# Kernel tuning notes

Hardware: AMD Instinct MI355X
Metric: run time of the kernel (lower is better)

The kernel has to match this reference:

```python
"""Hybrid diffusion / flow-matching backbone: DEPTH interleaved layers over latent tokens with an un-noised context prefix.

Layer i uses token mixer (i mod 2): 0 = multi-head latent attention (low-rank KV, decoupled 2-D axial rotary key),
1 = multi-scale centred pooling mixer (PoolFormer style). Every layer is followed by a PEER product-key expert FFN.
Each sub-layer: h = x*(1+scale)+shift (adaLN from SiLU(c) or SiLU(c_ctx)), x <- LayerNorm(alpha*x + gate*sublayer(h)).

Inputs:  x (BATCH, SEQ, D_MODEL), c (BATCH, D_MODEL), ctx (BATCH, CTX_LEN, D_MODEL), c_ctx (D_MODEL,), plus weights.
Output:  latent stream (BATCH, SEQ, D_MODEL).
"""
import jax, jax.numpy as jnp
from jax import lax

D_MODEL = 1024
BATCH = 2
SEQ = 8192
DEPTH = 4

GRID_W = 64
CTX_LEN = 256
N_MIXERS = 2
N_MLA_LAYERS = (DEPTH + N_MIXERS - 1) // N_MIXERS
N_POOL_LAYERS = DEPTH // N_MIXERS
MLA_HEADS = 8
QK_NOPE_DIM = 128
QK_ROPE_DIM = 64
V_HEAD_DIM = 128
Q_LORA_RANK = 384
KV_LORA_RANK = 256
MLA_IN_DIM = Q_LORA_RANK + KV_LORA_RANK + QK_ROPE_DIM
ROPE_THETA = 10000.0
Q_BLOCK = 128
POOL_WINDOWS = (2, 4, 8, 16)
N_POOL_GROUPS = 4
POOL_GROUP_DIM = D_MODEL // N_POOL_GROUPS
PEER_HEADS = 8
PEER_N_KEYS = 128
PEER_N_EXPERTS = PEER_N_KEYS * PEER_N_KEYS
PEER_QUERY_DIM = 256
PEER_HALF = PEER_QUERY_DIM // 2
PEER_TOPK = 16
PEER_BLOCK = 128
LN_EPS = 1e-5
RMS_EPS = 1e-6
DEEPNORM_ALPHA = (2.0 * DEPTH) ** 0.25
DEEPNORM_BETA = (8.0 * DEPTH) ** -0.25
N_MOD = 6


def _layernorm(x, g, b):
    xf = x.astype(jnp.float32)
    mu = jnp.mean(xf, axis=-1, keepdims=True)
    var = jnp.mean(jnp.square(xf - mu), axis=-1, keepdims=True)
    return ((xf - mu) * lax.rsqrt(var + LN_EPS) * g + b).astype(x.dtype)


def _rmsnorm(x, g):
    xf = x.astype(jnp.float32)
    return (xf * lax.rsqrt(jnp.mean(jnp.square(xf), axis=-1, keepdims=True) + RMS_EPS) * g).astype(x.dtype)


def _axial_rope_tables(n_tokens):
    rows_n = n_tokens // GRID_W
    row = jnp.repeat(jnp.arange(rows_n), GRID_W).astype(jnp.float32)
    col = jnp.tile(jnp.arange(GRID_W), rows_n).astype(jnp.float32)
    n_freq = QK_ROPE_DIM // 4
    freqs = ROPE_THETA ** (-jnp.arange(n_freq, dtype=jnp.float32) / n_freq)
    ang = jnp.concatenate([row[:, None] * freqs, col[:, None] * freqs], axis=-1)
    return jnp.cos(ang), jnp.sin(ang)


def _apply_rope(x, cos, sin):
    half = x.shape[-1] // 2
    xf = x.astype(jnp.float32)
    x1, x2 = xf[..., :half], xf[..., half:]
    return jnp.concatenate([x1 * cos - x2 * sin, x1 * sin + x2 * cos], axis=-1).astype(x.dtype)


def _block_attention(q, k, v):
    b, s, h, dk = q.shape
    scale = dk ** -0.5
    qb = q.reshape(b, s // Q_BLOCK, Q_BLOCK, h, dk).transpose(1, 0, 2, 3, 4)

    def one(qblk):
        sc = jnp.einsum('bqhd,bkhd->bhqk', qblk, k, preferred_element_type=jnp.float32) * scale
        p = jax.nn.softmax(sc, axis=-1).astype(v.dtype)
        return jnp.einsum('bhqk,bkhd->bqhd', p, v)

    o = lax.map(one, qb)
    return o.transpose(1, 0, 2, 3, 4).reshape(b, s, h * v.shape[-1])


def _mla_qkv(h, rope, w_in, q_norm_g, kv_norm_g, w_uq, w_ukv, with_queries):
    b, l, _ = h.shape
    z = h @ w_in
    c_q = z[..., :Q_LORA_RANK]
    c_kv = z[..., Q_LORA_RANK:Q_LORA_RANK + KV_LORA_RANK]
    k_rope = z[..., Q_LORA_RANK + KV_LORA_RANK:]
    kv = (_rmsnorm(c_kv, kv_norm_g) @ w_ukv).reshape(b, l, MLA_HEADS, QK_NOPE_DIM + V_HEAD_DIM)
    k_nope, v = kv[..., :QK_NOPE_DIM], kv[..., QK_NOPE_DIM:]
    if rope is not None:
        cos, sin = rope
        k_rope = _apply_rope(k_rope, cos, sin)
    k = jnp.concatenate([k_nope, jnp.broadcast_to(k_rope[:, :, None, :], (b, l, MLA_HEADS, QK_ROPE_DIM))], axis=-1)
    if not with_queries:
        return None, k, v
    q = (_rmsnorm(c_q, q_norm_g) @ w_uq).reshape(b, l, MLA_HEADS, QK_NOPE_DIM + QK_ROPE_DIM)
    q_nope, q_rope = q[..., :QK_NOPE_DIM], q[..., QK_NOPE_DIM:]
    if rope is not None:
        q_rope = _apply_rope(q_rope, cos[:, None, :], sin[:, None, :])
    return jnp.concatenate([q_nope, q_rope], axis=-1), k, v


def _centred_mean_minus_self(x, window):
    b, l, ch = x.shape
    xf = x.astype(jnp.float32)
    cs = jnp.concatenate([jnp.zeros((b, 1, ch), jnp.float32), jnp.cumsum(xf, axis=1)], axis=1)
    t = jnp.arange(l)
    lo = jnp.clip(t - window // 2, 0, l)
    hi = jnp.clip(t + window // 2, 0, l)
    tot = jnp.take(cs, hi, axis=1) - jnp.take(cs, lo, axis=1)
    cnt = (hi - lo).astype(jnp.float32)[None, :, None]
    return (tot / cnt - xf).astype(x.dtype)


def _pool_mixer(h, w_in, w_grp, scale, w_out):
    b, l, _ = h.shape
    zg = (h @ w_in).reshape(b, l, N_POOL_GROUPS, POOL_GROUP_DIM)
    pooled = jnp.stack([_centred_mean_minus_self(zg[:, :, g], POOL_WINDOWS[g]) for g in range(N_POOL_GROUPS)], axis=2)
    y = jnp.einsum('blgc,gcd->blgd', pooled, w_grp).reshape(b, l, D_MODEL) * scale
    return y @ w_out


def _peer(h, w_q, k1, k2, u_tab, v_tab):
    b, l, d = h.shape
    q = (h @ w_q).reshape(b, l, PEER_HEADS, 2, PEER_HALF)
    s1 = jnp.einsum('blhc,hnc->blhn', q[..., 0, :], k1, preferred_element_type=jnp.float32)
    s2 = jnp.einsum('blhc,hnc->blhn', q[..., 1, :], k2, preferred_element_type=jnp.float32)
    v1, i1 = lax.top_k(s1, PEER_TOPK)
    v2, i2 = lax.top_k(s2, PEER_TOPK)
    cand_s = (v1[..., :, None] + v2[..., None, :]).reshape(b, l, PEER_HEADS, PEER_TOPK * PEER_TOPK)
    cand_i = (i1[..., :, None] * PEER_N_KEYS + i2[..., None, :]).reshape(b, l, PEER_HEADS, PEER_TOPK * PEER_TOPK)
    top_s, pos = lax.top_k(cand_s, PEER_TOPK)
    idx = jnp.take_along_axis(cand_i, pos, axis=-1)
    g = jax.nn.softmax(top_s, axis=-1).astype(h.dtype)
    n_blk = (b * l) // PEER_BLOCK
    n_sel = PEER_HEADS * PEER_TOPK
    hb = h.reshape(n_blk, PEER_BLOCK, d)
    ib = idx.reshape(n_blk, PEER_BLOCK, n_sel)
    gb = g.reshape(n_blk, PEER_BLOCK, n_sel)

    def one(args):
        hx, ix, gx = args
        u = jnp.take(u_tab, ix, axis=0)
        a = jax.nn.gelu(jnp.einsum('ted,td->te', u, hx), approximate=False)
        vv = jnp.take(v_tab, ix, axis=0)
        return jnp.einsum('te,ted->td', gx * a, vv)

    return lax.map(one, (hb, ib, gb)).reshape(b, l, d)


def _post_norm(x, y, gate, g, b):
    return _layernorm(DEEPNORM_ALPHA * x + gate * y, g, b)


def setup_inputs(seed: int = 0) -> dict:
    key = jax.random.key(seed)
    ks = jax.random.split(key, 24)
    nrm = lambda k, shp, s: jax.random.normal(k, shp, jnp.float32) * s
    D = D_MODEL
    return {
        "x": nrm(ks[0], (BATCH, SEQ, D), 1.0),
        "c": nrm(ks[1], (BATCH, D), 1.0),
        "ctx": nrm(ks[2], (BATCH, CTX_LEN, D), 1.0),
        "c_ctx": nrm(ks[3], (D,), 1.0),
        "w_mod": nrm(ks[4], (DEPTH, D, N_MOD * D), 0.5 * D ** -0.5),
        "b_mod": nrm(ks[5], (DEPTH, N_MOD * D), 0.02),
        "ln_g": 1.0 + nrm(ks[6], (DEPTH, 2, D), 0.05),
        "ln_b": nrm(ks[7], (DEPTH, 2, D), 0.02),
        "mla_w_in": nrm(ks[8], (N_MLA_LAYERS, D, MLA_IN_DIM), D ** -0.5),
        "mla_q_norm": 1.0 + nrm(ks[9], (N_MLA_LAYERS, Q_LORA_RANK), 0.05),
        "mla_kv_norm": 1.0 + nrm(ks[10], (N_MLA_LAYERS, KV_LORA_RANK), 0.05),
        "mla_w_uq": nrm(ks[11], (N_MLA_LAYERS, Q_LORA_RANK, MLA_HEADS * (QK_NOPE_DIM + QK_ROPE_DIM)), Q_LORA_RANK ** -0.5),
        "mla_w_ukv": nrm(ks[12], (N_MLA_LAYERS, KV_LORA_RANK, MLA_HEADS * (QK_NOPE_DIM + V_HEAD_DIM)), KV_LORA_RANK ** -0.5),
        "mla_w_o": nrm(ks[13], (N_MLA_LAYERS, MLA_HEADS * V_HEAD_DIM, D), DEEPNORM_BETA * (MLA_HEADS * V_HEAD_DIM) ** -0.5),
        "pool_w_in": nrm(ks[14], (N_POOL_LAYERS, D, D), D ** -0.5),
        "pool_w_grp": nrm(ks[15], (N_POOL_LAYERS, N_POOL_GROUPS, POOL_GROUP_DIM, POOL_GROUP_DIM), POOL_GROUP_DIM ** -0.5),
        "pool_scale": 1.0 + nrm(ks[16], (N_POOL_LAYERS, D), 0.1),
        "pool_w_out": nrm(ks[17], (N_POOL_LAYERS, D, D), DEEPNORM_BETA * D ** -0.5),
        "peer_w_q": nrm(ks[18], (DEPTH, D, PEER_HEADS * PEER_QUERY_DIM), D ** -0.5),
        "peer_k1": nrm(ks[19], (DEPTH, PEER_HEADS, PEER_N_KEYS, PEER_HALF), PEER_HALF ** -0.5),
        "peer_k2": nrm(ks[20], (DEPTH, PEER_HEADS, PEER_N_KEYS, PEER_HALF), PEER_HALF ** -0.5),
        "peer_u": nrm(ks[21], (DEPTH, PEER_N_EXPERTS, D), D ** -0.5),
        "peer_v": nrm(ks[22], (DEPTH, PEER_N_EXPERTS, D), DEEPNORM_BETA),
    }


def reference(x, c, ctx, c_ctx, w_mod, b_mod, ln_g, ln_b, mla_w_in, mla_q_norm, mla_kv_norm, mla_w_uq, mla_w_ukv, mla_w_o,
              pool_w_in, pool_w_grp, pool_scale, pool_w_out, peer_w_q, peer_k1, peer_k2, peer_u, peer_v):
    b, s, _ = x.shape
    rope = _axial_rope_tables(s)
    silu_c = jax.nn.silu(c)
    silu_ctx = jax.nn.silu(c_ctx)
    for i in range(DEPTH):
        mixer = i % N_MIXERS
        j = i // N_MIXERS
        ctx_needed = any(k % N_MIXERS == 0 for k in range(i + 1, DEPTH))
        ml = (silu_c @ w_mod[i] + b_mod[i])[:, None, :]
        mc = silu_ctx @ w_mod[i] + b_mod[i]
        sh1, sc1, g1, sh2, sc2, g2 = jnp.split(ml, N_MOD, axis=-1)
        csh1, csc1, cg1, csh2, csc2, cg2 = jnp.split(mc, N_MOD, axis=-1)
        hx = x * (1.0 + sc1) + sh1
        hc = ctx * (1.0 + csc1) + csh1
        if mixer == 0:
            w = (mla_w_in[j], mla_q_norm[j], mla_kv_norm[j], mla_w_uq[j], mla_w_ukv[j])
            q, k, v = _mla_qkv(hx, rope, *w, True)
            qc, kc, vc = _mla_qkv(hc, None, *w, ctx_needed)
            y = _block_attention(q, jnp.concatenate([k, kc], axis=1), jnp.concatenate([v, vc], axis=1)) @ mla_w_o[j]
            if ctx_needed:
                yc = _block_attention(qc, kc, vc) @ mla_w_o[j]
        else:
            w = (pool_w_in[j], pool_w_grp[j], pool_scale[j], pool_w_out[j])
            y = _pool_mixer(hx, *w)
            if ctx_needed:
                yc = _pool_mixer(hc, *w)
        pw = (peer_w_q[i], peer_k1[i], peer_k2[i], peer_u[i], peer_v[i])
        x = _post_norm(x, y, g1, ln_g[i, 0], ln_b[i, 0])
        x = _post_norm(x, _peer(x * (1.0 + sc2) + sh2, *pw), g2, ln_g[i, 1], ln_b[i, 1])
        if ctx_needed:
            ctx = _post_norm(ctx, yc, cg1, ln_g[i, 0], ln_b[i, 0])
            ctx = _post_norm(ctx, _peer(ctx * (1.0 + csc2) + csh2, *pw), cg2, ln_g[i, 1], ln_b[i, 1])
    return x
```

## Files before the change

### kernel.hip

```cpp
#include <hip/hip_runtime.h>
#include <hip/hip_cooperative_groups.h>
#include <cstdio>
#include <cstdint>
#include <cstring>
namespace cg = cooperative_groups;

#ifndef MK_ONE_LAUNCH
#define MK_ONE_LAUNCH 1
#endif

#ifndef PROBE_PH
#define PROBE_PH -1
#endif
#ifndef PROBE_N
#define PROBE_N 0
#endif
#ifndef PROBE_MODE
#define PROBE_MODE 0
#endif
#define DEV __device__ __forceinline__
#define PHASE __device__ __forceinline__
typedef _Float16 hf;
typedef _Float16 h2v __attribute__((ext_vector_type(2)));
typedef _Float16 h4v __attribute__((ext_vector_type(4)));
typedef _Float16 h8v __attribute__((ext_vector_type(8)));
typedef short s4v __attribute__((ext_vector_type(4)));
typedef float f4v __attribute__((ext_vector_type(4)));
typedef float f16v __attribute__((ext_vector_type(16)));
typedef unsigned u4v __attribute__((ext_vector_type(4)));
typedef int i4v __attribute__((ext_vector_type(4)));
typedef float f2v __attribute__((ext_vector_type(2)));

constexpr int DM = 1024, NB = 2, SEQ = 8192, DEPTH = 4, CTXL = 256;
constexpr int NTOK = NB * SEQ;
constexpr int NCTX = NB * CTXL;
constexpr int MALL = NTOK + NCTX;
constexpr int TKV = SEQ + CTXL;
constexpr int NH = 8, DK = 192, DV = 128;
constexpr int NEXP = 16384;
constexpr float ALPHA = 1.681792830507429f;
constexpr float LN_EPS = 1e-5f, RMS_EPS = 1e-6f;
constexpr int NTHR = 512;

constexpr size_t al256(size_t x) { return (x + 255) & ~(size_t)255; }
constexpr size_t OFF_BAR = 0;
constexpr size_t OFF_MOD = 16384;
constexpr size_t OFF_ROPE = OFF_MOD + al256((size_t)4 * 3 * 6144 * 4);
constexpr size_t OFF_X = OFF_ROPE + (size_t)2 * 8192 * 32 * 4;
constexpr size_t SZ_A32 = (size_t)MALL * 1024 * 4, SZ_A16 = (size_t)MALL * 1024 * 2;
constexpr size_t OFF_H = OFF_X + SZ_A32;
constexpr size_t OFF_Z = OFF_H + SZ_A16;
constexpr size_t OFF_ATT = OFF_Z + SZ_A16;
constexpr size_t OFF_Y = OFF_ATT + SZ_A16;
constexpr size_t OFF_PQ = OFF_Y + SZ_A16;
constexpr size_t OFF_Q = OFF_PQ + 2 * SZ_A16;
constexpr size_t OFF_QC = OFF_Q + (size_t)NB * NH * SEQ * DK * 2;
constexpr size_t OFF_K = OFF_QC + (size_t)NB * NH * CTXL * DK * 2;
constexpr size_t OFF_KR = OFF_K + (size_t)NB * NH * TKV * 128 * 2;
constexpr size_t OFF_V = OFF_KR + (size_t)NB * TKV * 64 * 2;
constexpr size_t OFF_IDX = OFF_V + (size_t)NB * NH * TKV * DV * 2;
constexpr size_t OFF_G = OFF_IDX + (size_t)MALL * 128 * 4;
constexpr size_t OFF_WIN = OFF_G + (size_t)MALL * 128 * 4;
constexpr size_t OFF_WUQ = OFF_WIN + (size_t)2 * 768 * 1024 * 2;
constexpr size_t OFF_WUKV = OFF_WUQ + (size_t)2 * 1536 * 384 * 2;
constexpr size_t OFF_WO = OFF_WUKV + (size_t)2 * 2048 * 256 * 2;
constexpr size_t OFF_PWIN = OFF_WO + (size_t)2 * 1024 * 1024 * 2;
constexpr size_t OFF_PGRP = OFF_PWIN + (size_t)2 * 1024 * 1024 * 2;
constexpr size_t OFF_PWOUT = OFF_PGRP + (size_t)2 * 1024 * 256 * 2;
constexpr size_t OFF_PEERWQ = OFF_PWOUT + (size_t)2 * 1024 * 1024 * 2;
constexpr size_t OFF_K1 = OFF_PEERWQ + (size_t)4 * 2048 * 1024 * 2;
constexpr size_t OFF_K2 = OFF_K1 + (size_t)4 * 8 * 128 * 128 * 2;
constexpr size_t OFF_U8 = OFF_K2 + (size_t)4 * 8 * 128 * 128 * 2;
constexpr size_t OFF_V8 = OFF_U8 + (size_t)4 * NEXP * 1024;
constexpr size_t OFF_SU = OFF_V8 + (size_t)4 * NEXP * 1024;
constexpr size_t OFF_SV = OFF_SU + (size_t)4 * NEXP * 4;
constexpr size_t OFF_PD = OFF_SV + (size_t)4 * NEXP * 4;
constexpr size_t OFF_W = OFF_PD + (size_t)8 * MALL * 128 * 4;
constexpr size_t OFF_RSSP = OFF_W + (size_t)MALL * 128 * 4;
constexpr size_t WS_END = OFF_RSSP + (size_t)MALL * 8 * 4;

struct TJob { const float* src; hf* dst; const float* gs; int K, N, Npad, tile0; };
constexpr int NJOBS = 28;
struct Params {
  const float* in[23];
  float* out;
  char* ws;
  TJob jobs[NJOBS];
  int njobs, ntiles, pad0, pad1;
};
typedef const __attribute__((address_space(4))) Params* PP;
enum { I_X = 0, I_C, I_CTX, I_CCTX, I_WMOD, I_BMOD, I_LNG, I_LNB, I_MWIN, I_MQN, I_MKVN, I_MWUQ, I_MWUKV, I_MWO, I_PWIN, I_PGRP, I_PSCALE, I_PWOUT, I_EWQ, I_EK1, I_EK2, I_EU, I_EV };

DEV int get_tid() { int t = __builtin_amdgcn_workitem_id_x(); asm volatile("" : "+v"(t)); return t; }
DEV int crow(int r, int hi) { return (r & 3) + 8 * (r >> 2) + 4 * hi; }
DEV float wave_sum(float v) {
#pragma unroll
  for (int o = 32; o > 0; o >>= 1) v += __shfl_xor(v, o);
  return v;
}
DEV float dot8(h8v a, h8v b, float c) {
  const h2v* pa = (const h2v*)&a; const h2v* pb = (const h2v*)&b;
#pragma unroll
  for (int i = 0; i < 4; ++i) c = __builtin_amdgcn_fdot2(pa[i], pb[i], c, false);
  return c;
}
DEV float silu(float x) { return x / (1.f + __expf(-x)); }

constexpr int G_BM = 256, G_BN = 128, G_BK = 64;
constexpr int LDS_A_BYTES = G_BM * G_BK * 2, LDS_B_BYTES = G_BN * G_BK * 2;
constexpr int G_STAGES = 3;
constexpr int LDS_RS_OFF = G_STAGES * (LDS_A_BYTES + LDS_B_BYTES);
constexpr int NQL = 0;
constexpr int LDS_ATT = 3 * 16384 + 3 * 24576 + 2048 + 8 * NQL * 1024, LDS_GEMM = LDS_RS_OFF + 2048;
constexpr int LDS_TOTAL = LDS_ATT > LDS_GEMM ? LDS_ATT : LDS_GEMM;
DEV int swz(int row, int ch) { return row * 128 + ((ch ^ ((row >> 1) & 7)) << 4); }
DEV void glds16(const hf* src, char* lds_dst) { __builtin_amdgcn_global_load_lds((const unsigned*)src, (unsigned __attribute__((address_space(3)))*)lds_dst, 16, 0, 0); }


DEV h4v pack4(float a, float b, float c, float d) { h4v t; t[0] = (hf)a; t[1] = (hf)b; t[2] = (hf)c; t[3] = (hf)d; return t; }
struct EpiStore {
  hf* out; int ldo; const float* cscale;
  DEV void operator()(const f16v (&acc)[2][2], int m0, int n0, int wr, int wc, int r32, int hi, float*, char* stage) const {
    const int cb = n0 + wc * 64 + 4 * hi, lane = r32 + 32 * hi;
    f4v cs[2][4];
#pragma unroll
    for (int ni = 0; ni < 2; ++ni)
#pragma unroll
      for (int g = 0; g < 4; ++g) { cs[ni][g] = (f4v){1.f, 1.f, 1.f, 1.f}; if (cscale) cs[ni][g] = *(const f4v*)(cscale + cb + ni * 32 + g * 8); }
#pragma unroll
    for (int mi = 0; mi < 2; ++mi) {
#pragma unroll
      for (int ni = 0; ni < 2; ++ni)
#pragma unroll
        for (int g = 0; g < 4; ++g)
          *(h4v*)(stage + r32 * 144 + (ni * 32 + g * 8 + 4 * hi) * 2) = pack4(acc[ni][mi][4 * g] * cs[ni][g][0], acc[ni][mi][4 * g + 1] * cs[ni][g][1], acc[ni][mi][4 * g + 2] * cs[ni][g][2], acc[ni][mi][4 * g + 3] * cs[ni][g][3]);
      asm volatile("s_waitcnt lgkmcnt(0)" ::: "memory");
      hf* dst = out + (size_t)(m0 + wr * 64 + mi * 32 + (lane >> 3)) * ldo + n0 + wc * 64 + (lane & 7) * 8;
#pragma unroll
      for (int i = 0; i < 4; ++i) { const h8v v = *(const h8v*)(stage + (i * 8 + (lane >> 3)) * 144 + (lane & 7) * 16); *(h8v*)(dst + (size_t)(i * 8) * ldo) = v; }
      asm volatile("s_waitcnt lgkmcnt(0)" ::: "memory");
    }
  }
};
struct EpiZ {
  hf* Z; hf* KR; const float* cosT; const float* sinT; float* RSSP;
  DEV void operator()(const f16v (&acc)[2][2], int m0, int n0, int wr, int wc, int r32, int hi, float* rsl, char*) const {
    const int cb = n0 + wc * 64 + 4 * hi;
#pragma unroll
    for (int mi = 0; mi < 2; ++mi) { float q = 0.f;
#pragma unroll
      for (int ni = 0; ni < 2; ++ni)
#pragma unroll
        for (int r = 0; r < 16; ++r) q = fmaf(acc[ni][mi][r], acc[ni][mi][r], q);
      { auto rr = __builtin_amdgcn_permlane32_swap(__float_as_uint(q), __float_as_uint(q), false, false); q = __uint_as_float(rr[0]) + __uint_as_float(rr[1]); }
      if (hi == 0) rsl[wc * 256 + wr * 64 + mi * 32 + r32] = q; }
    __syncthreads();
    { const int t = get_tid(); if (t < 256) RSSP[(size_t)(m0 + t) * 8 + (n0 >> 7)] = rsl[t] + rsl[256 + t]; }
#pragma unroll
    for (int mi = 0; mi < 2; ++mi) {
      const int row = m0 + wr * 64 + mi * 32 + r32;
      hf* dst = Z + (size_t)row * 768 + cb;
#pragma unroll
      for (int ni = 0; ni < 2; ++ni)
#pragma unroll
        for (int g = 0; g < 4; ++g) *(h4v*)(dst + ni * 32 + g * 8) = pack4(acc[ni][mi][4 * g], acc[ni][mi][4 * g + 1], acc[ni][mi][4 * g + 2], acc[ni][mi][4 * g + 3]);
      if (n0 + wc * 64 == 640) {
        int bt; const bool rope = row < NTOK; const int s = row & 8191;
        if (rope) bt = (row >> 13) * TKV + s; else { const int rr = row - NTOK; bt = (rr >> 8) * TKV + SEQ + (rr & 255); }
        hf* d = KR + (size_t)bt * 64 + 4 * hi;
#pragma unroll
        for (int g = 0; g < 4; ++g) {
          f4v c = {1.f, 1.f, 1.f, 1.f}, sn = {0.f, 0.f, 0.f, 0.f};
          if (rope) { c = *(const f4v*)(cosT + s * 32 + g * 8 + 4 * hi); sn = *(const f4v*)(sinT + s * 32 + g * 8 + 4 * hi); }
          float o1[4], o2[4];
#pragma unroll
          for (int i = 0; i < 4; ++i) { const float x1 = acc[0][mi][4 * g + i], x2 = acc[1][mi][4 * g + i]; o1[i] = x1 * c[i] - x2 * sn[i]; o2[i] = x1 * sn[i] + x2 * c[i]; }
          *(h4v*)(d + g * 8) = pack4(o1[0], o1[1], o1[2], o1[3]); *(h4v*)(d + 32 + g * 8) = pack4(o2[0], o2[1], o2[2], o2[3]);
        }
      }
    }
  }
};
struct EpiQ {
  hf* Q; hf* Qc; const float* cosT; const float* sinT; const float* RSSP;
  DEV void operator()(const f16v (&acc)[2][2], int m0, int n0, int wr, int wc, int r32, int hi, float*, char*) const {
    const int cc = (n0 + wc * 64) >> 6, head = cc / 3, part = cc - head * 3;
#pragma unroll
    for (int mi = 0; mi < 2; ++mi) {
      const int lr = wr * 64 + mi * 32 + r32, row = m0 + lr; const float* pp = RSSP + (size_t)row * 8; const float sc = rsqrtf((pp[0] + pp[1] + pp[2]) * (1.f / 384.f) + RMS_EPS);
      hf* dst; const bool rope = (part == 2) && (row < NTOK); const int s = row & 8191;
      if (row < NTOK) dst = Q + ((size_t)((row >> 13) * NH + head) * SEQ + s) * DK;
      else { const int rr = row - NTOK; dst = Qc + ((size_t)((rr >> 8) * NH + head) * CTXL + (rr & 255)) * DK; }
      dst += part * 64 + 4 * hi;
#pragma unroll
      for (int g = 0; g < 4; ++g) {
        f4v c = {1.f, 1.f, 1.f, 1.f}, sn = {0.f, 0.f, 0.f, 0.f};
        if (rope) { c = *(const f4v*)(cosT + s * 32 + g * 8 + 4 * hi); sn = *(const f4v*)(sinT + s * 32 + g * 8 + 4 * hi); }
        float o1[4], o2[4];
#pragma unroll
        for (int i = 0; i < 4; ++i) { const float x1 = acc[0][mi][4 * g + i] * sc, x2 = acc[1][mi][4 * g + i] * sc; o1[i] = x1 * c[i] - x2 * sn[i]; o2[i] = x1 * sn[i] + x2 * c[i]; }
        *(h4v*)(dst + g * 8) = pack4(o1[0], o1[1], o1[2], o1[3]); *(h4v*)(dst + 32 + g * 8) = pack4(o2[0], o2[1], o2[2], o2[3]);
      }
    }
  }
};
struct EpiKV {
  hf* Kb; long voff; const float* RSSP;
  DEV void operator()(const f16v (&acc)[2][2], int m0, int n0, int wr, int wc, int r32, int hi, float*, char*) const {
    const int cc = (n0 + wc * 64) >> 6, head = cc >> 2, part = cc & 3;
    hf* basep = Kb + (part >= 2 ? voff : 0l) + (part & 1) * 64 + 4 * hi;
#pragma unroll
    for (int mi = 0; mi < 2; ++mi) {
      const int lr = wr * 64 + mi * 32 + r32, row = m0 + lr; const float* pp = RSSP + (size_t)row * 8; const float sc = rsqrtf((pp[3] + pp[4]) * (1.f / 256.f) + RMS_EPS);
      int b, t;
      if (row < NTOK) { b = row >> 13; t = row & 8191; } else { const int rr = row - NTOK; b = rr >> 8; t = SEQ + (rr & 255); }
      hf* d = basep + ((size_t)(b * NH + head) * TKV + t) * 128;
#pragma unroll
      for (int ni = 0; ni < 2; ++ni)
#pragma unroll
        for (int g = 0; g < 4; ++g) *(h4v*)(d + ni * 32 + g * 8) = pack4(acc[ni][mi][4 * g] * sc, acc[ni][mi][4 * g + 1] * sc, acc[ni][mi][4 * g + 2] * sc, acc[ni][mi][4 * g + 3] * sc);
    }
  }
};

template <class Epi>
PHASE void gemm_phase(const hf* A, int lda, const hf* Bt, int ldb, int M, int N, int K, int group_k, const Epi& epi, char* lds, int bid, int nblk, bool dry) {
  const int ntn = N / G_BN, ntm = M / G_BM, x = bid & 7, nx8 = nblk >> 3;
  const int myM = (ntm - x + 7) >> 3, nitems = myM * ntn;
  if (bid >= nx8 * 8) return;
  const int tid = get_tid(), wid = tid >> 6, lane = tid & 63, r32 = lane & 31, hi = lane >> 5;
  const int wr = wid >> 1, wc = wid & 1;
  char* As = lds; char* Bs = lds + G_STAGES * LDS_A_BYTES;
  char* adst = As + (wid * 32) * 128; char* bdst = Bs + (wid * 16) * 128;
  char* stage = wid < 7 ? As + 2 * LDS_A_BYTES + wid * 4608 : Bs + 2 * LDS_B_BYTES;
  const int nk = K / G_BK;
  const hf* ag[4]; const hf* bg[2];
#define G_PTRS(m0_, n0_) do { const hf* Ap_ = A + (group_k ? ((n0_) / group_k) * group_k : 0);                                                             \
    _Pragma("unroll") for (int j = 0; j < 4; ++j) { const int r = wid * 32 + j * 8 + (lane >> 3), c = (lane & 7) ^ ((r >> 1) & 7); ag[j] = Ap_ + (size_t)((m0_) + r) * lda + c * 8; } \
    _Pragma("unroll") for (int j = 0; j < 2; ++j) { const int r = wid * 16 + j * 8 + (lane >> 3), c = (lane & 7) ^ ((r >> 1) & 7); bg[j] = Bt + (size_t)((n0_) + r) * ldb + c * 8; } } while (0)
#define G_ISSUE(buf, ko) do { if (dry && PROBE_MODE == 2) break; _Pragma("unroll") for (int j = 0; j < 4; ++j) glds16(ag[j] + (ko), adst + (buf) * LDS_A_BYTES + j * 1024); \
    _Pragma("unroll") for (int j = 0; j < 2; ++j) glds16(bg[j] + (ko), bdst + (buf) * LDS_B_BYTES + j * 1024); } while (0)
  int li = bid >> 3;
  if (li >= nitems) return;
  int m0, n0;
  { const int q = li / ntn, nt = li - q * ntn; m0 = (x + 8 * q) * G_BM; n0 = nt * G_BN; }
  G_PTRS(m0, n0); G_ISSUE(0, 0); if (nk > 1) G_ISSUE(1, G_BK);
  for (;;) {
    f16v acc[2][2];
#pragma unroll
    for (int i = 0; i < 2; ++i)
#pragma unroll
      for (int j = 0; j < 2; ++j)
#pragma unroll
        for (int r = 0; r < 16; ++r) acc[i][j][r] = 0.f;
    int cur = 0;
    for (int kt = 0; kt < nk; ++kt) {
      if (kt + 1 < nk) asm volatile("s_waitcnt vmcnt(6) lgkmcnt(0)" ::: "memory"); else asm volatile("s_waitcnt vmcnt(0) lgkmcnt(0)" ::: "memory");
      __builtin_amdgcn_s_barrier();
      asm volatile("" ::: "memory");
      const bool pf = (kt + 2 < nk) && !(dry && PROBE_MODE == 2); const int nb = cur == 0 ? 2 : cur - 1; const int pko = (kt + 2) * G_BK;
      const char* Ab = As + cur * LDS_A_BYTES; const char* Bb = Bs + cur * LDS_B_BYTES;
      if (!(dry && PROBE_MODE == 3)) {
        h8v fa[2][2], fb[2][2];
#define G_FRAG(S, ks_) do { const int ch_ = (ks_) * 2 + hi; fa[S][0] = *(const h8v*)(Ab + swz(wr * 64 + r32, ch_)); fa[S][1] = *(const h8v*)(Ab + swz(wr * 64 + 32 + r32, ch_)); \
          fb[S][0] = *(const h8v*)(Bb + swz(wc * 64 + r32, ch_)); fb[S][1] = *(const h8v*)(Bb + swz(wc * 64 + 32 + r32, ch_)); } while (0)
        G_FRAG(0, 0);
#pragma unroll
        for (int ks = 0; ks < 4; ++ks) {
          const int S = ks & 1;
          if (ks < 3) G_FRAG(S ^ 1, ks + 1);
          if (pf && ks < 3) {
            if (ks < 2) { glds16(ag[2 * ks] + pko, adst + nb * LDS_A_BYTES + (2 * ks) * 1024); glds16(ag[2 * ks + 1] + pko, adst + nb * LDS_A_BYTES + (2 * ks + 1) * 1024); }
            else { glds16(bg[0] + pko, bdst + nb * LDS_B_BYTES); glds16(bg[1] + pko, bdst + nb * LDS_B_BYTES + 1024); }
          }
          acc[0][0] = __builtin_amdgcn_mfma_f32_32x32x16_f16(fb[S][0], fa[S][0], acc[0][0], 0, 0, 0);
          acc[0][1] = __builtin_amdgcn_mfma_f32_32x32x16_f16(fb[S][0], fa[S][1], acc[0][1], 0, 0, 0);
          acc[1][0] = __builtin_amdgcn_mfma_f32_32x32x16_f16(fb[S][1], fa[S][0], acc[1][0], 0, 0, 0);
          acc[1][1] = __builtin_amdgcn_mfma_f32_32x32x16_f16(fb[S][1], fa[S][1], acc[1][1], 0, 0, 0);
          __builtin_amdgcn_sched_barrier(0);
        }
#undef G_FRAG
      }
      cur = cur == 2 ? 0 : cur + 1;
    }
    asm volatile("s_waitcnt lgkmcnt(0)" ::: "memory");
    __syncthreads();
    const int cm0 = m0, cn0 = n0;
    li += nx8;
    const bool more = li < nitems;
    if (more) { const int q = li / ntn, nt = li - q * ntn; m0 = (x + 8 * q) * G_BM; n0 = nt * G_BN; G_PTRS(m0, n0); G_ISSUE(0, 0); if (nk > 1) G_ISSUE(1, G_BK); }
    if (dry && PROBE_MODE == 1) { float sink = 0.f;
#pragma unroll
      for (int i = 0; i < 2; ++i)
#pragma unroll
        for (int j = 0; j < 2; ++j)
#pragma unroll
          for (int r = 0; r < 16; ++r) sink += acc[i][j][r];
      if (sink == 1.2345e-30f) *(float*)(lds + LDS_RS_OFF) = sink; }
    else epi(acc, cm0, cn0, wr, wc, r32, hi, (float*)(lds + LDS_RS_OFF), stage);
    if (!more) break;
  }
#undef G_PTRS
#undef G_ISSUE
  __syncthreads();
}

constexpr int SHM_V = 64 * DV * 2, SHM_K = 64 * DK * 2;
#define KSWZ(row, colB) ((row) * 384 + ((colB) ^ ((((row) >> 1) & 7) << 4)))
#define SBAR() __builtin_amdgcn_sched_barrier(0)
constexpr float ATT_SCALE = 0.07216878364870322f;
constexpr float ATT_THR = 8.f;

DEV unsigned cvtpk(float lo, float hi) { h2v t; t.x = (hf)lo; t.y = (hf)hi; return *(unsigned*)&t; }

DEV void partialSM(f16v& p0, f16v& p1, float& m_reg, float& mn, float& alpha, bool dry = false) {
  if (dry && PROBE_MODE == 5) { mn = m_reg; alpha = 1.f; return; }
  constexpr float C = ATT_SCALE * 1.4426950408889634f;
  float pmax = p0[0];
#pragma unroll
  for (int r = 1; r < 16; ++r) pmax = fmaxf(pmax, p0[r]);
#pragma unroll
  for (int r = 0; r < 16; ++r) pmax = fmaxf(pmax, p1[r]);
  { auto rr = __builtin_amdgcn_permlane32_swap(__float_as_uint(pmax), __float_as_uint(pmax), false, false);
    pmax = fmaxf(__uint_as_float(rr[0]), __uint_as_float(rr[1])); }
  if (__builtin_expect(__all(pmax - m_reg <= ATT_THR / ATT_SCALE), 1)) { mn = m_reg; alpha = 1.f; }
  else { mn = fmaxf(m_reg, pmax); alpha = __builtin_amdgcn_exp2f((m_reg - mn) * C); m_reg = mn; }
  const float mnC = -mn * C;
#pragma unroll
  for (int r = 0; r < 16; ++r) p0[r] = fmaf(p0[r], C, mnC);
#pragma unroll
  for (int r = 0; r < 16; ++r) p1[r] = fmaf(p1[r], C, mnC);
#pragma unroll
  for (int r = 0; r < 16; ++r) p0[r] = __builtin_amdgcn_exp2f(p0[r]);
}
DEV void finishSM(f16v& p0, f16v& p1, float alpha, float& l_reg, h8v& pa0, h8v& pa1, h8v& pa2, h8v& pa3, bool dry = false) {
  if (dry && PROBE_MODE == 5) { l_reg += p0[0] + p1[0];
#pragma unroll
    for (int i = 0; i < 8; ++i) { pa0[i] = (hf)p0[i]; pa1[i] = (hf)p0[8 + i]; pa2[i] = (hf)p1[i]; pa3[i] = (hf)p1[8 + i]; } return; }
#pragma unroll
  for (int r = 0; r < 16; ++r) p1[r] = __builtin_amdgcn_exp2f(p1[r]);
  float ps = 0.f;
#pragma unroll
  for (int r = 0; r < 16; ++r) ps += p0[r];
#pragma unroll
  for (int r = 0; r < 16; ++r) ps += p1[r];
  { auto rr = __builtin_amdgcn_permlane32_swap(__float_as_uint(ps), __float_as_uint(ps), false, false);
    ps = __uint_as_float(rr[0]) + __uint_as_float(rr[1]); }
  l_reg = l_reg * alpha + ps;
#define PK4(P, BASE, OUT) do { unsigned a0 = cvtpk(P[BASE + 0], P[BASE + 1]), a1 = cvtpk(P[BASE + 2], P[BASE + 3]);   \
    unsigned b0 = cvtpk(P[BASE + 4], P[BASE + 5]), b1 = cvtpk(P[BASE + 6], P[BASE + 7]);                              \
    auto r0 = __builtin_amdgcn_permlane32_swap(a0, b0, false, false); auto r1 = __builtin_amdgcn_permlane32_swap(a1, b1, false, false); \
    u4v w = {r0[0], r1[0], r0[1], r1[1]}; OUT = *reinterpret_cast<h8v*>(&w); } while (0)
  PK4(p0, 0, pa0); PK4(p0, 8, pa1); PK4(p1, 0, pa2); PK4(p1, 8, pa3);
#undef PK4
}
DEV void qkt(f16v& p0, f16v& p1, const char* Ks, const h8v* qr, const char* qrl, int r32, int hi) {
#pragma unroll
  for (int r = 0; r < 16; ++r) { p0[r] = 0.f; p1[r] = 0.f; }
#pragma unroll
  for (int d0 = 0; d0 < 12; ++d0) {
    const int cb = (d0 * 16 + hi * 8) * 2;
    const h8v b0 = *reinterpret_cast<const h8v*>(Ks + KSWZ(r32, cb));
    const h8v b1 = *reinterpret_cast<const h8v*>(Ks + KSWZ(32 + r32, cb));
    const h8v q = d0 < 12 - NQL ? qr[d0 < 12 - NQL ? d0 : 0] : *reinterpret_cast<const h8v*>(qrl + (d0 - (12 - NQL)) * 1024);
    p0 = __builtin_amdgcn_mfma_f32_32x32x16_f16(b0, q, p0, 0, 0, 0);
    p1 = __builtin_amdgcn_mfma_f32_32x32x16_f16(b1, q, p1, 0, 0, 0);
  }
}
DEV int v_st(int k, int c) { const int kk = (k & ~0xC) | ((k & 4) << 1) | ((k & 8) >> 1); return ((kk >> 3) * 4 + (c >> 5)) * 512 + ((kk & 7) * 32 + (c & 31)) * 2; }
DEV int v_rd_base(int lane) { return ((lane & 3) << 3) | (((lane >> 2) & 3) << 6) | (((lane >> 4) & 1) << 5) | (((lane >> 5) & 1) << 8); }
constexpr int v_rd_off(int d0, int ks, int half) { return d0 * 512 + ks * 4096 + half * 2048; }
template <int OFF> DEV s4v tr_read(int vb) {
  s4v r; asm volatile("ds_read_b64_tr_b16 %0, %1 offset:%2" : "=&v"(r) : "v"(vb), "i"(OFF) : "memory"); return r;
}
template <int D0> DEV void pv_one(f16v& od, int vb, h8v pa0, h8v pa1, h8v pa2, h8v pa3) {
  const s4v l0 = tr_read<v_rd_off(D0, 0, 0)>(vb), h0 = tr_read<v_rd_off(D0, 0, 1)>(vb), l1 = tr_read<v_rd_off(D0, 1, 0)>(vb), h1 = tr_read<v_rd_off(D0, 1, 1)>(vb);
  const s4v l2 = tr_read<v_rd_off(D0, 2, 0)>(vb), h2 = tr_read<v_rd_off(D0, 2, 1)>(vb), l3 = tr_read<v_rd_off(D0, 3, 0)>(vb), h3 = tr_read<v_rd_off(D0, 3, 1)>(vb);
  asm volatile("s_waitcnt lgkmcnt(0)" ::: "memory"); SBAR();
#define PKV(L, H) ({ s4v l_ = (L), h_ = (H); short __attribute__((ext_vector_type(8))) t_ = {l_[0], l_[1], l_[2], l_[3], h_[0], h_[1], h_[2], h_[3]}; *reinterpret_cast<h8v*>(&t_); })
  od = __builtin_amdgcn_mfma_f32_32x32x16_f16(pa0, PKV(l0, h0), od, 0, 0, 0);
  od = __builtin_amdgcn_mfma_f32_32x32x16_f16(pa1, PKV(l1, h1), od, 0, 0, 0);
  od = __builtin_amdgcn_mfma_f32_32x32x16_f16(pa2, PKV(l2, h2), od, 0, 0, 0);
  od = __builtin_amdgcn_mfma_f32_32x32x16_f16(pa3, PKV(l3, h3), od, 0, 0, 0);
#undef PKV
}
DEV void pv_d0(f16v* o, int vb, h8v pa0, h8v pa1, h8v pa2, h8v pa3) {
  pv_one<0>(o[0], vb, pa0, pa1, pa2, pa3); pv_one<1>(o[1], vb, pa0, pa1, pa2, pa3); pv_one<2>(o[2], vb, pa0, pa1, pa2, pa3); pv_one<3>(o[3], vb, pa0, pa1, pa2, pa3);
}

DEV void attn_body(const hf* __restrict__ Qb, const hf* __restrict__ Kh, const hf* __restrict__ Rh, const hf* __restrict__ Vh, hf* __restrict__ Ob, int seq, char* lds, bool dry) {
  const int tid = get_tid(), wid = tid >> 6, lane = tid & 63, r32 = lane & 31, hi = lane >> 5;
  char* V_lds = lds; char* K_lds = lds + 2 * SHM_V;
  float* wsm = (float*)(lds + 2 * SHM_V + 2 * SHM_K) + wid * 64; float* li_l = wsm; float* al_l = wsm + 32;
  float m_reg = -1e30f, l_reg = 0.f; f16v o[4]; h8v qr[12 - NQL];
  char* qrl = lds + 2 * SHM_V + 2 * SHM_K + 2048 + wid * (NQL * 1024) + lane * 16;
#pragma unroll
  for (int d = 0; d < 4; ++d)
#pragma unroll
    for (int r = 0; r < 16; ++r) o[d][r] = 0.f;
  const hf* Qw = Qb + (size_t)(wid * 32 + r32) * DK + hi * 8;
#pragma unroll
  for (int d0 = 0; d0 < 12 - NQL; ++d0) qr[d0] = *(const h8v*)(Qw + d0 * 16);
#pragma unroll
  for (int d0 = 12 - NQL; d0 < 12; ++d0) *(h8v*)(qrl + (d0 - (12 - NQL)) * 1024) = *(const h8v*)(Qw + d0 * 16);
  const int sr = tid >> 4, sc = (tid & 15) * 8, vst0 = v_st(sr, sc), vst1 = v_st(32 + sr, sc);
  const int krow = tid >> 3, kch = tid & 7, kst = KSWZ(krow, kch * 16);
  const int vb0 = (int)(uintptr_t)V_lds + v_rd_base(lane);
  const hf* Vg = Vh + (size_t)sr * DV + sc; const hf* Kg = Kh + (size_t)krow * 128 + kch * 8; const hf* Rg = Rh + (size_t)krow * 64 + kch * 8;
  h8v vs0 = {}, vs1 = {}, ks0 = {}, ks1 = {}, ks2 = {};
#define SLOAD(k0) do { if (dry && PROBE_MODE == 6) break; vs0 = *(const h8v*)(Vg + (size_t)(k0) * DV); vs1 = *(const h8v*)(Vg + (size_t)((k0) + 32) * DV); \
    ks0 = *(const h8v*)(Kg + (size_t)(k0) * 128); ks1 = *(const h8v*)(Kg + (size_t)(k0) * 128 + 64); ks2 = *(const h8v*)(Rg + (size_t)(k0) * 64); } while (0)
#define SWRITE(b) do { if (dry && PROBE_MODE == 6) break; *(h8v*)(V_lds + (b) * SHM_V + vst0) = vs0; *(h8v*)(V_lds + (b) * SHM_V + vst1) = vs1;          \
    *(h8v*)(K_lds + (b) * SHM_K + kst) = ks0; *(h8v*)(K_lds + (b) * SHM_K + kst + 128) = ks1; *(h8v*)(K_lds + (b) * SHM_K + kst + 256) = ks2; } while (0)
#define RESC(a) do { if (__any((a) < 1.f)) { if (hi == 0) al_l[r32] = (a); asm volatile("s_waitcnt lgkmcnt(0)" ::: "memory"); \
    _Pragma("unroll") for (int d = 0; d < 4; ++d) _Pragma("unroll") for (int r = 0; r < 16; ++r) o[d][r] *= al_l[crow(r, hi)]; } } while (0)
  f16v pA0, pA1, pB0, pB1; float mnA, mnB, alA, alB; h8v pa0, pa1, pa2, pa3; const int NT = seq / 64;
  SLOAD(0); SWRITE(0); __syncthreads();
  qkt(pA0, pA1, K_lds, qr, qrl, r32, hi); partialSM(pA0, pA1, m_reg, mnA, alA, dry);
  SLOAD(64);
  SWRITE(1); __syncthreads();
  for (int j = 1; j + 1 < NT; j += 2) {
    SBAR(); qkt(pB0, pB1, K_lds + SHM_K, qr, qrl, r32, hi);
    finishSM(pA0, pA1, alA, l_reg, pa0, pa1, pa2, pa3, dry); SBAR();
    SLOAD((j + 1) * 64); SBAR();
    if (!(dry && PROBE_MODE == 4)) pv_d0(o, vb0, pa0, pa1, pa2, pa3); partialSM(pB0, pB1, m_reg, mnB, alB, dry);
    __syncthreads(); SWRITE(0);
    RESC(alB); __syncthreads();
    SBAR(); qkt(pA0, pA1, K_lds, qr, qrl, r32, hi);
    finishSM(pB0, pB1, alB, l_reg, pa0, pa1, pa2, pa3, dry); SBAR();
    SLOAD((j + 2) * 64); SBAR();
    if (!(dry && PROBE_MODE == 4)) pv_d0(o, vb0 + SHM_V, pa0, pa1, pa2, pa3); partialSM(pA0, pA1, m_reg, mnA, alA, dry);
    __syncthreads(); SWRITE(1);
    RESC(alA); __syncthreads();
  }
  SBAR(); qkt(pB0, pB1, K_lds + SHM_K, qr, qrl, r32, hi);
  finishSM(pA0, pA1, alA, l_reg, pa0, pa1, pa2, pa3, dry); SBAR();
  if (!(dry && PROBE_MODE == 4)) pv_d0(o, vb0, pa0, pa1, pa2, pa3); partialSM(pB0, pB1, m_reg, mnB, alB, dry);
  __syncthreads(); RESC(alB);
  finishSM(pB0, pB1, alB, l_reg, pa0, pa1, pa2, pa3, dry); SBAR();
  if (!(dry && PROBE_MODE == 4)) pv_d0(o, vb0 + SHM_V, pa0, pa1, pa2, pa3);
  if (hi == 0) li_l[r32] = l_reg; asm volatile("s_waitcnt lgkmcnt(0)" ::: "memory");
  float rli[16];
#pragma unroll
  for (int r = 0; r < 16; ++r) rli[r] = __builtin_amdgcn_rcpf(li_l[crow(r, hi)]);
  hf* Ow = Ob + (size_t)(wid * 32) * 1024;
#pragma unroll
  for (int r = 0; r < 16; ++r) { const int orow = crow(r, hi);
#pragma unroll
    for (int d0 = 0; d0 < 4; ++d0) Ow[(size_t)orow * 1024 + d0 * 32 + r32] = (hf)(o[d0][r] * rli[r]); }
  __syncthreads();
#undef SLOAD
#undef SWRITE
#undef RESC
}


constexpr int AK_SLOT = 24576, AV_SLOT = 16384, A_RING = 3;
constexpr int A_VOFF = A_RING * AK_SLOT, A_WOFF = A_VOFF + A_RING * AV_SLOT, A_QOFF = A_WOFF + 2048;
DEV void qkt2(f16v& p0, f16v& p1, const int (&kb)[4], const h8v* qr, const char* qrl) {
#pragma unroll
  for (int r = 0; r < 16; ++r) { p0[r] = 0.f; p1[r] = 0.f; }
  __builtin_amdgcn_s_setprio(1);
#pragma unroll
  for (int d0 = 0; d0 < 12; ++d0) {
    const char* kp = (const char*)(uintptr_t)0;
    (void)kp;
    const int a = kb[d0 & 3] + (d0 >> 2) * 8192;
    const h8v b0 = *reinterpret_cast<const __attribute__((address_space(3))) h8v*>((unsigned)a);
    const h8v b1 = *reinterpret_cast<const __attribute__((address_space(3))) h8v*>((unsigned)(a + 4096));
    const h8v q = d0 < 12 - NQL ? qr[d0 < 12 - NQL ? d0 : 0] : *reinterpret_cast<const h8v*>(qrl + (d0 - (12 - NQL)) * 1024);
    p0 = __builtin_amdgcn_mfma_f32_32x32x16_f16(b0, q, p0, 0, 0, 0);
    p1 = __builtin_amdgcn_mfma_f32_32x32x16_f16(b1, q, p1, 0, 0, 0);
  }
  __builtin_amdgcn_s_setprio(0);
}
DEV void attn_body_dma(const hf* __restrict__ Qb, const hf* __restrict__ Kh, const hf* __restrict__ Rh, const hf* __restrict__ Vh, hf* __restrict__ Ob, int seq, char* lds, bool dry) {
  const int tid = get_tid(), wid = tid >> 6, lane = tid & 63, r32 = lane & 31, hi = lane >> 5;
  float* wsm = (float*)(lds + A_WOFF) + wid * 64; float* li_l = wsm; float* al_l = wsm + 32;
  float m_reg = -1e30f, l_reg = 0.f; f16v o[4]; h8v qr[12 - NQL];
  char* qrl = lds + A_QOFF + wid * (NQL * 1024) + lane * 16;
#pragma unroll
  for (int d = 0; d < 4; ++d)
#pragma unroll
    for (int r = 0; r < 16; ++r) o[d][r] = 0.f;
  const hf* Qw = Qb + (size_t)(wid * 32 + r32) * DK + hi * 8;
#pragma unroll
  for (int d0 = 0; d0 < 12 - NQL; ++d0) qr[d0] = *(const h8v*)(Qw + d0 * 16);
#pragma unroll
  for (int d0 = 12 - NQL; d0 < 12; ++d0) *(h8v*)(qrl + (d0 - (12 - NQL)) * 1024) = *(const h8v*)(Qw + d0 * 16);
  const hf *sk0, *sk1, *sk2, *sv0, *sv1;
  { const int row = 8 * wid + (lane >> 3), c = (lane & 7) ^ ((row >> 1) & 7);
    sk0 = Kh + (size_t)row * 128 + c * 8; sk1 = sk0 + 64; sk2 = Rh + (size_t)row * 64 + c * 8;
    const int st0 = 4 * wid + (lane >> 5), st1 = st0 + 2;
    const int kk0 = (st0 >> 2) * 8 + ((lane & 31) >> 2), kk1 = (st1 >> 2) * 8 + ((lane & 31) >> 2);
    const int k0_ = (kk0 & ~0xC) | ((kk0 & 4) << 1) | ((kk0 & 8) >> 1), k1_ = (kk1 & ~0xC) | ((kk1 & 4) << 1) | ((kk1 & 8) >> 1);
    sv0 = Vh + (size_t)k0_ * 128 + (st0 & 3) * 32 + (lane & 3) * 8; sv1 = Vh + (size_t)k1_ * 128 + (st1 & 3) * 32 + (lane & 3) * 8; }
  char* kdst = lds + wid * 1024; char* vdst = lds + A_VOFF + wid * 2048;
#define A_DMA(slot, t) do { if (dry && PROBE_MODE == 6) break; const size_t ko_ = (size_t)(t) * 64; char* kd_ = kdst + (slot) * AK_SLOT; char* vd_ = vdst + (slot) * AV_SLOT;         \
    glds16(sk0 + ko_ * 128, kd_); glds16(sk1 + ko_ * 128, kd_ + 8192); glds16(sk2 + ko_ * 64, kd_ + 16384); glds16(sv0 + ko_ * 128, vd_); glds16(sv1 + ko_ * 128, vd_ + 1024); } while (0)
  int ko4[4];
#pragma unroll
  for (int j = 0; j < 4; ++j) ko4[j] = (int)(uintptr_t)lds + r32 * 128 + (((2 * j + hi) ^ ((r32 >> 1) & 7)) << 4);
  const int vb0 = (int)(uintptr_t)lds + A_VOFF + v_rd_base(lane);
#define RESC2(a) do { if (__any((a) < 1.f)) { if (hi == 0) al_l[r32] = (a); asm volatile("s_waitcnt lgkmcnt(0)" ::: "memory"); \
    _Pragma("unroll") for (int d = 0; d < 4; ++d) _Pragma("unroll") for (int r = 0; r < 16; ++r) o[d][r] *= al_l[crow(r, hi)]; } } while (0)
#define A_KB(slot) do { _Pragma("unroll") for (int j = 0; j < 4; ++j) kb[j] = ko4[j] + (slot) * AK_SLOT; } while (0)
#define A_NEXT(s_) ((s_) == 2 ? 0 : (s_) + 1)
  f16v pA0, pA1, pB0, pB1; float mnA, mnB, alA, alB; h8v pa0, pa1, pa2, pa3; const int NT = seq / 64;
  int kb[4];
  A_DMA(0, 0); A_DMA(1, 1);
  __syncthreads();
  A_KB(0); qkt2(pA0, pA1, kb, qr, qrl); partialSM(pA0, pA1, m_reg, mnA, alA, dry);
  if (2 < NT) A_DMA(2, 2);
  int sc = 1;
  for (int j = 1; j + 1 < NT; j += 2) {
    { const int sp = sc == 0 ? 2 : sc - 1;
      SBAR(); A_KB(sc); qkt2(pB0, pB1, kb, qr, qrl);
      finishSM(pA0, pA1, alA, l_reg, pa0, pa1, pa2, pa3, dry); SBAR();
      if (!(dry && PROBE_MODE == 4)) pv_d0(o, vb0 + sp * AV_SLOT, pa0, pa1, pa2, pa3);
      partialSM(pB0, pB1, m_reg, mnB, alB, dry);
      __syncthreads();
      if (j + 2 < NT) A_DMA(sp, j + 2);
      RESC2(alB); sc = A_NEXT(sc); }
    { const int sp = sc == 0 ? 2 : sc - 1;
      SBAR(); A_KB(sc); qkt2(pA0, pA1, kb, qr, qrl);
      finishSM(pB0, pB1, alB, l_reg, pa0, pa1, pa2, pa3, dry); SBAR();
      if (!(dry && PROBE_MODE == 4)) pv_d0(o, vb0 + sp * AV_SLOT, pa0, pa1, pa2, pa3);
      partialSM(pA0, pA1, m_reg, mnA, alA, dry);
      __syncthreads();
      if (j + 3 < NT) A_DMA(sp, j + 3);
      RESC2(alA); sc = A_NEXT(sc); }
  }
  { const int sp = sc == 0 ? 2 : sc - 1;
    SBAR(); A_KB(sc); qkt2(pB0, pB1, kb, qr, qrl);
    finishSM(pA0, pA1, alA, l_reg, pa0, pa1, pa2, pa3, dry); SBAR();
    if (!(dry && PROBE_MODE == 4)) pv_d0(o, vb0 + sp * AV_SLOT, pa0, pa1, pa2, pa3);
    partialSM(pB0, pB1, m_reg, mnB, alB, dry);
    RESC2(alB);
    finishSM(pB0, pB1, alB, l_reg, pa0, pa1, pa2, pa3, dry); SBAR();
    if (!(dry && PROBE_MODE == 4)) pv_d0(o, vb0 + sc * AV_SLOT, pa0, pa1, pa2, pa3); }
  if (hi == 0) li_l[r32] = l_reg; asm volatile("s_waitcnt lgkmcnt(0)" ::: "memory");
  float rli[16];
#pragma unroll
  for (int r = 0; r < 16; ++r) rli[r] = __builtin_amdgcn_rcpf(li_l[crow(r, hi)]);
  hf* Ow = Ob + (size_t)(wid * 32) * 1024;
#pragma unroll
  for (int r = 0; r < 16; ++r) { const int orow = crow(r, hi);
#pragma unroll
    for (int d0 = 0; d0 < 4; ++d0) Ow[(size_t)orow * 1024 + d0 * 32 + r32] = (hf)(o[d0][r] * rli[r]); }
  __syncthreads();
#undef A_DMA
#undef RESC2
#undef A_KB
#undef A_NEXT
}

PHASE void attn_phase(PP p, bool with_ctx, char* lds, int bid, int nblk, bool dry) {
  const hf* Q = (const hf*)(p->ws + OFF_Q); const hf* Qc = (const hf*)(p->ws + OFF_QC);
  const hf* Kb = (const hf*)(p->ws + OFF_K); const hf* KR = (const hf*)(p->ws + OFF_KR); const hf* Vb = (const hf*)(p->ws + OFF_V); hf* O = (hf*)(p->ws + OFF_ATT);
  const int nx = NB * NH * (SEQ / 256), nitems = nx + (with_ctx ? NB * NH : 0);
  for (int it = bid; it < nitems; it += nblk) {
    const bool isx = it < nx;
    const int rnd = it >> 8, w = it & 255;
    const int bh = isx ? (w & 7) + 8 * rnd : it - nx, qb = isx ? (w >> 3) : 0;
    const int b = bh >> 3, h = bh & 7, koff = isx ? 0 : SEQ, seq = isx ? TKV : CTXL;
    const hf* Qp = isx ? Q + ((size_t)bh * SEQ + qb * 256) * DK : Qc + (size_t)bh * CTXL * DK;
    const size_t orow = isx ? (size_t)(b * SEQ + qb * 256) : (size_t)(NTOK + b * CTXL);
    if (dry) O = (hf*)(p->ws + OFF_PD);
    attn_body_dma(Qp, Kb + ((size_t)bh * TKV + koff) * 128, KR + ((size_t)b * TKV + koff) * 64, Vb + ((size_t)bh * TKV + koff) * DV, O + orow * 1024 + h * DV, seq, lds, dry);
  }
}

DEV void ln_row(float (&v)[16], int lane, const float* lg, const float* lb, float* xo, hf* ho, const float* sc, const float* sh) {
  float s = 0.f;
#pragma unroll
  for (int i = 0; i < 16; ++i) s += v[i];
  const float mean = wave_sum(s) * (1.f / 1024.f);
  float q = 0.f;
#pragma unroll
  for (int i = 0; i < 16; ++i) { const float d = v[i] - mean; q += d * d; }
  const float rstd = rsqrtf(wave_sum(q) * (1.f / 1024.f) + LN_EPS);
#pragma unroll
  for (int hh = 0; hh < 2; ++hh) {
    const int c0 = hh * 512 + lane * 8;
    float xn[8];
#pragma unroll
    for (int i = 0; i < 8; ++i) xn[i] = (v[hh * 8 + i] - mean) * rstd * lg[c0 + i] + lb[c0 + i];
    if (xo) { *(f4v*)(xo + c0) = (f4v){xn[0], xn[1], xn[2], xn[3]}; *(f4v*)(xo + c0 + 4) = (f4v){xn[4], xn[5], xn[6], xn[7]}; }
    if (ho) { h8v t;
#pragma unroll
      for (int i = 0; i < 8; ++i) t[i] = (hf)(xn[i] * (1.f + sc[c0 + i]) + sh[c0 + i]);
      *(h8v*)(ho + c0) = t; }
  }
}
DEV const float* modp(PP p, int layer, int row, int chunk) { const int mi = row < NTOK ? (row >> 13) : 2; return (const float*)(p->ws + OFF_MOD) + ((size_t)(layer * 3 + mi) * 6 + chunk) * 1024; }

PHASE void ln_phase(PP p, int layer, int which, int M, int bid, int nblk, bool dry) {
  const int wid = get_tid() >> 6, lane = get_tid() & 63;
  float* X = (float*)(p->ws + OFF_X); const hf* Y = (const hf*)(p->ws + OFF_Y); hf* H = (hf*)(p->ws + OFF_H);
  const float* lg = p->in[I_LNG] + (size_t)(layer * 2 + which) * 1024; const float* lb = p->in[I_LNB] + (size_t)(layer * 2 + which) * 1024;
  const bool last = which == 1 && layer == DEPTH - 1;
  for (int row = bid * 8 + wid; row < M; row += nblk * 8) {
    const float* gate = modp(p, layer, row, which ? 5 : 2);
    const float* shn = which ? modp(p, last ? layer : layer + 1, row, 0) : modp(p, layer, row, 3);
    const float* scn = which ? modp(p, last ? layer : layer + 1, row, 1) : modp(p, layer, row, 4);
    float v[16];
#pragma unroll
    for (int hh = 0; hh < 2; ++hh) {
      const int c0 = hh * 512 + lane * 8;
      const f4v x0 = *(const f4v*)(X + (size_t)row * 1024 + c0), x1 = *(const f4v*)(X + (size_t)row * 1024 + c0 + 4);
      const h8v y = *(const h8v*)(Y + (size_t)row * 1024 + c0);
#pragma unroll
      for (int i = 0; i < 4; ++i) { v[hh * 8 + i] = ALPHA * x0[i] + gate[c0 + i] * (float)y[i]; v[hh * 8 + 4 + i] = ALPHA * x1[i] + gate[c0 + 4 + i] * (float)y[4 + i]; }
    }
    float* xo = dry ? (float*)(p->ws + OFF_PD) + (size_t)row * 1024 : (last ? p->out + (size_t)row * 1024 : X + (size_t)row * 1024);
    hf* ho = dry ? (hf*)(p->ws + OFF_Z) + (size_t)row * 1024 : (last ? (hf*)nullptr : H + (size_t)row * 1024);
    ln_row(v, lane, lg, lb, xo, ho, scn, shn);
  }
}

PHASE void pool_phase(PP p, int M, int bid, int nblk) {
  const hf* Z = (const hf*)(p->ws + OFF_Z); hf* P = (hf*)(p->ws + OFF_ATT);
  const long total = (long)(M / 16) * 128;
  for (long idx = (long)bid * NTHR + get_tid(); idx < total; idx += (long)nblk * NTHR) {
    const int run = (int)(idx >> 7), ch = (int)(idx & 127), g = ch >> 5, half = 1 << g;
    const int row0 = run * 16;
    int base, L, t0;
    if (row0 < NTOK) { base = row0 & ~8191; L = SEQ; t0 = row0 & 8191; } else { const int rr = row0 - NTOK; base = NTOK + (rr & ~255); L = CTXL; t0 = rr & 255; }
    const hf* Zc = Z + (size_t)base * 1024 + ch * 8;
    float s[8] = {0, 0, 0, 0, 0, 0, 0, 0};
    { const int lo = max(t0 - half, 0), hi = min(t0 + half, L);
      for (int u = lo; u < hi; ++u) { const h8v z = *(const h8v*)(Zc + (size_t)u * 1024);
#pragma unroll
        for (int i = 0; i < 8; ++i) s[i] += (float)z[i]; } }
#pragma unroll 4
    for (int k = 0; k < 16; ++k) {
      const int t = t0 + k, lo = max(t - half, 0), hi = min(t + half, L);
      const h8v zs = *(const h8v*)(Zc + (size_t)t * 1024); const float inv = 1.f / (float)(hi - lo);
      h8v o;
#pragma unroll
      for (int i = 0; i < 8; ++i) o[i] = (hf)(s[i] * inv - (float)zs[i]);
      *(h8v*)(P + (size_t)(base + t) * 1024 + ch * 8) = o;
      if (k < 15) {
        if (t + half < L) { const h8v z = *(const h8v*)(Zc + (size_t)(t + half) * 1024);
#pragma unroll
          for (int i = 0; i < 8; ++i) s[i] += (float)z[i]; }
        if (t - half >= 0) { const h8v z = *(const h8v*)(Zc + (size_t)(t - half) * 1024);
#pragma unroll
          for (int i = 0; i < 8; ++i) s[i] -= (float)z[i]; }
      }
    }
  }
}

DEV unsigned pack_key(float f, unsigned id, unsigned mask) { const unsigned u = __float_as_uint(f); const unsigned m = u ^ ((u & 0x80000000u) ? 0xFFFFFFFFu : 0x80000000u); return (m & ~mask) | id; }
DEV float unpack_val(unsigned key, unsigned mask) { const unsigned m = key & ~mask; const unsigned u = (m & 0x80000000u) ? (m ^ 0x80000000u) : ~m; return __uint_as_float(u); }
DEV void cas(unsigned& a, unsigned& b) { const unsigned mx = a > b ? a : b, mn = a > b ? b : a; a = mx; b = mn; }
template <int N> DEV void bitonic_sort_desc(unsigned (&k)[N]) {
#pragma unroll
  for (int size = 2; size <= N; size <<= 1)
#pragma unroll
    for (int stride = size >> 1; stride > 0; stride >>= 1)
#pragma unroll
      for (int i = 0; i < N; ++i) { const int j = i ^ stride; if (j > i) { if ((i & size) == 0) cas(k[i], k[j]); else cas(k[j], k[i]); } }
}
DEV void bitonic_merge16(unsigned (&k)[16]) {
#pragma unroll
  for (int stride = 8; stride > 0; stride >>= 1)
#pragma unroll
    for (int i = 0; i < 16; ++i) { const int j = i ^ stride; if (j > i) cas(k[i], k[j]); }
}
DEV void merge_top16(unsigned (&a)[16], const unsigned (&b)[16]) {
#pragma unroll
  for (int i = 0; i < 16; ++i) { const unsigned y = b[15 - i]; a[i] = a[i] > y ? a[i] : y; }
  bitonic_merge16(a);
}
DEV void local_top16(const f16v (&acc)[4], int hi, unsigned (&outk)[16]) {
  unsigned g[16], t[16];
#pragma unroll
  for (int mt = 0; mt < 4; ++mt) {
#pragma unroll
    for (int r = 0; r < 16; ++r) t[r] = pack_key(acc[mt][r], (unsigned)(mt * 32 + (r & 3) + 8 * (r >> 2) + 4 * hi), 0x7Fu);
    bitonic_sort_desc<16>(t);
    if (mt == 0) {
#pragma unroll
      for (int r = 0; r < 16; ++r) g[r] = t[r];
    } else merge_top16(g, t);
  }
#pragma unroll
  for (int r = 0; r < 16; ++r) outk[r] = g[r];
}

PHASE void topk_phase(PP p, int layer, int M, char* lds, int bid, int nblk) {
  const int tid = get_tid(), wid = tid >> 6, lane = tid & 63, r32 = lane & 31, hi = lane >> 5;
  const hf* PQ = (const hf*)(p->ws + OFF_PQ);
  int* IDX = (int*)(p->ws + OFF_IDX); float* G = (float*)(p->ws + OFF_G);
  const int h = bid & 7, nper = nblk >> 3;
  char* Klds = lds;
  unsigned char* lut = (unsigned char*)lds + 65536 + wid * 2048 + lane * 32;
  if (bid < nper * 8) {
#pragma unroll
    for (int half = 0; half < 2; ++half) {
      const hf* Kg = (const hf*)(p->ws + (half ? OFF_K2 : OFF_K1)) + ((size_t)(layer * NH + h) * 128) * 128;
#pragma unroll
      for (int q = 0; q < 4; ++q) { const int cidx = tid + q * NTHR, row = cidx >> 4, ch = cidx & 15;
        *(h8v*)(Klds + half * 32768 + row * 256 + ((ch ^ (row & 15)) << 4)) = *(const h8v*)(Kg + (size_t)row * 128 + ch * 8); }
    }
  }
  __syncthreads();
  for (int mt256 = bid >> 3; mt256 < M / 256 && bid < nper * 8; mt256 += nper) {
    const int token = mt256 * 256 + wid * 32 + r32;
    unsigned A1[16], A2[16];
#pragma unroll
    for (int half = 0; half < 2; ++half) {
      f16v acc[4];
#pragma unroll
      for (int m = 0; m < 4; ++m)
#pragma unroll
        for (int r = 0; r < 16; ++r) acc[m][r] = 0.f;
      const hf* qp = PQ + (size_t)token * 2048 + h * 256 + half * 128 + hi * 8;
      h8v bq[8];
#pragma unroll
      for (int ks = 0; ks < 8; ++ks) bq[ks] = *(const h8v*)(qp + ks * 16);
#pragma unroll
      for (int ks = 0; ks < 8; ++ks) {
#pragma unroll
        for (int m = 0; m < 4; ++m) {
          const int row = m * 32 + r32;
          const h8v ak = *(const h8v*)(Klds + half * 32768 + row * 256 + (((ks * 2 + hi) ^ (row & 15)) << 4));
          acc[m] = __builtin_amdgcn_mfma_f32_32x32x16_f16(ak, bq[ks], acc[m], 0, 0, 0);
        }
      }
      if (half == 0) local_top16(acc, hi, A1); else local_top16(acc, hi, A2);
    }
    unsigned L[16];
    {
      unsigned Bq[16];
#pragma unroll
      for (int i = 0; i < 16; ++i) { auto rr = __builtin_amdgcn_permlane32_swap(A1[i], A2[i], false, false); L[i] = rr[0]; Bq[i] = rr[1]; }
      merge_top16(L, Bq);
    }
    float f1[16], f2[16];
    {
      unsigned pk1 = 0, pk2 = 0, w1[4], w2[4];
#pragma unroll
      for (int i = 0; i < 16; ++i) {
        auto rr = __builtin_amdgcn_permlane32_swap(L[i], L[i], false, false);
        const unsigned k1 = rr[0], k2 = rr[1];
        f1[i] = unpack_val(k1, 0x7Fu); f2[i] = unpack_val(k2, 0x7Fu);
        pk1 |= (k1 & 0x7Fu) << (8 * (i & 3)); pk2 |= (k2 & 0x7Fu) << (8 * (i & 3));
        if ((i & 3) == 3) { w1[i >> 2] = pk1; w2[i >> 2] = pk2; pk1 = 0; pk2 = 0; }
      }
      *(u4v*)(lut) = (u4v){w1[0], w1[1], w1[2], w1[3]}; *(u4v*)(lut + 16) = (u4v){w2[0], w2[1], w2[2], w2[3]};
    }
    unsigned c[64];
    {
      int n = 0;
#pragma unroll
      for (int a = 0; a < 16; ++a)
#pragma unroll
        for (int b = 0; b < 16; ++b) if ((a + 1) * (b + 1) <= 16) { c[n] = pack_key(f1[a] + f2[b], (unsigned)(a * 16 + b), 0xFFu); ++n; }
#pragma unroll
      for (int i = 50; i < 64; ++i) c[i] = 0u;
    }
    unsigned T[16];
    {
      unsigned t[16];
#pragma unroll
      for (int grp = 0; grp < 4; ++grp) {
#pragma unroll
        for (int r = 0; r < 16; ++r) t[r] = c[grp * 16 + r];
        bitonic_sort_desc<16>(t);
        if (grp == 0) {
#pragma unroll
          for (int r = 0; r < 16; ++r) T[r] = t[r];
        } else merge_top16(T, t);
      }
    }
    float sv[16]; const float mx = unpack_val(T[0], 0xFFu); float den = 0.f;
#pragma unroll
    for (int i = 0; i < 16; ++i) { sv[i] = __expf(unpack_val(T[i], 0xFFu) - mx); den += sv[i]; }
    const float rden = 1.f / den;
    asm volatile("s_waitcnt lgkmcnt(0)" ::: "memory");
    if (hi == 0) {
      int* ip = IDX + (size_t)token * 128 + h * 16; float* gp = G + (size_t)token * 128 + h * 16;
#pragma unroll
      for (int i = 0; i < 16; ++i) {
        const unsigned id = T[i] & 0xFFu; const int a = id >> 4, b = id & 15;
        const int i1 = lut[a], i2 = lut[16 + b];
        ip[i] = i1 * 128 + i2; gp[i] = sv[i] * rden;
      }
    }
  }
}

DEV float gelu_exact(float x) { return 0.5f * x * (1.f + erff(x * 0.7071067811865476f)); }

struct XRole { int lx, nlx, rank, cnt; };
constexpr int CTL_WORDS = 8;
#define LAS3 __attribute__((address_space(3)))
DEV XRole get_role(PP p, char* lds, int bid, int nblk, bool one_launch) {
  XRole r;
  if (!one_launch) { r.lx = bid & 7; r.nlx = 8; r.rank = bid >> 3; r.cnt = (nblk + 7 - (bid & 7)) >> 3; return r; }
  volatile LAS3 unsigned* st = (volatile LAS3 unsigned*)(lds + LDS_TOTAL);
  if (__builtin_amdgcn_workitem_id_x() == 0 && st[7] == 0u) {
    unsigned* bar = (unsigned*)(p->ws + OFF_BAR); const unsigned x = st[3];
    unsigned lx = 0, nlx = 0, cnt = 1;
    for (unsigned j = 0; j < 16; ++j) { const unsigned c = __hip_atomic_load(&bar[256 + 64 * j], __ATOMIC_RELAXED, __HIP_MEMORY_SCOPE_AGENT); if (c > 0u) { if (j < x) ++lx; ++nlx; } if (j == x) cnt = c > 0u ? c : 1u; }
    st[4] = lx; st[5] = nlx > 0u ? nlx : 1u; st[6] = cnt; st[7] = 1u;
  }
  __syncthreads();
  r.lx = __builtin_amdgcn_readfirstlane((int)st[4]); r.nlx = __builtin_amdgcn_readfirstlane((int)st[5]); r.cnt = __builtin_amdgcn_readfirstlane((int)st[6]); r.rank = __builtin_amdgcn_readfirstlane((int)st[2]);
  return r;
}
DEV void fp8x16_to_f32(u4v d, float (&o)[16]) {
#pragma unroll
  for (int q = 0; q < 4; ++q) { const f2v lo = __builtin_amdgcn_cvt_pk_f32_fp8((int)d[q], false), hi = __builtin_amdgcn_cvt_pk_f32_fp8((int)d[q], true); o[4 * q] = lo[0]; o[4 * q + 1] = lo[1]; o[4 * q + 2] = hi[0]; o[4 * q + 3] = hi[1]; }
}
DEV void* uniform_ptr(const void* q) { const unsigned long long b = (unsigned long long)q; const unsigned lo = __builtin_amdgcn_readfirstlane((unsigned)b), hi = __builtin_amdgcn_readfirstlane((unsigned)(b >> 32)); return (void*)(((unsigned long long)hi << 32) | lo); }
template <int CTRL> DEV float dpp_mov(float v) { return __builtin_bit_cast(float, __builtin_amdgcn_update_dpp(0, __builtin_bit_cast(int, v), CTRL, 0xF, 0xF, true)); }
PHASE void peer_u_phase(PP p, int layer, int M, const XRole r, int bid, int nblk) {
  const int tid = get_tid(), wid = tid >> 6, lane = tid & 63, g = lane >> 3, c = lane & 7;
  const hf* H = (const hf*)(p->ws + OFF_H); const int* IDX = (const int*)(p->ws + OFF_IDX);
  const int t0 = r.rank * 8 + wid, step = r.cnt * 8;
  const int slot_out = g * 16 + ((c & 4) ? 8 : 0) + ((c & 1) ? 4 : 0) + ((c & 2) ? 2 : 0);
  for (int s = r.lx; s < 8; s += r.nlx) {
    const __amdgpu_buffer_rsrc_t rs = __builtin_amdgcn_make_buffer_rsrc(uniform_ptr(p->ws + OFF_U8 + ((size_t)(layer * 8 + s) * NEXP) * 128), 0, NEXP * 128, 0x00020000);
    float* PDs = (float*)(p->ws + OFF_PD) + (size_t)s * MALL * 128 + slot_out;
    const hf* Hs = H + s * 128 + c * 16;
    int eA[16]; u4v dA[16], dB[16]; h8v hA0, hA1, hB0, hB1;
#define U_LOADE(E, tok) do { const i4v* ip_ = (const i4v*)(IDX + (size_t)(tok) * 128 + g * 16); _Pragma("unroll") for (int q = 0; q < 4; ++q) { const i4v t_ = ip_[q]; E[4 * q] = t_[0]; E[4 * q + 1] = t_[1]; E[4 * q + 2] = t_[2]; E[4 * q + 3] = t_[3]; } } while (0)
#define U_ISSUE(D, E, H0, H1, tok) do { _Pragma("unroll") for (int i = 0; i < 16; ++i) D[i] = __builtin_amdgcn_raw_buffer_load_b128(rs, E[i] * 128 + c * 16, 0, 0); \
    H0 = *(const h8v*)(Hs + (size_t)(tok) * 1024); H1 = *(const h8v*)(Hs + (size_t)(tok) * 1024 + 8); } while (0)
#define U_COMPUTE(D, H0, H1, tok) do { const h2v* hp0_ = (const h2v*)&H0; const h2v* hp1_ = (const h2v*)&H1; float pd[16];                        \
    _Pragma("unroll") for (int i = 0; i < 16; ++i) { float a = 0.f;                                                                                  \
      _Pragma("unroll") for (int q = 0; q < 4; ++q) { const int dw = (int)D[i][q];                                                                   \
        a = __builtin_amdgcn_fdot2(__builtin_amdgcn_cvt_scalef32_pk_f16_fp8(dw, 1.0f, false), q < 2 ? hp0_[2 * q] : hp1_[2 * q - 4], a, false);     \
        a = __builtin_amdgcn_fdot2(__builtin_amdgcn_cvt_scalef32_pk_f16_fp8(dw, 1.0f, true), q < 2 ? hp0_[2 * q + 1] : hp1_[2 * q - 3], a, false); } \
      pd[i] = a; }                                                                                                                                    \
    float r8[8], r4[4], r2[2];                                                                                                                        \
    _Pragma("unroll") for (int k = 0; k < 8; ++k) { const float keep = (c & 4) ? pd[8 + k] : pd[k], send = (c & 4) ? pd[k] : pd[8 + k]; r8[k] = keep + dpp_mov<0x141>(send); } \
    _Pragma("unroll") for (int k = 0; k < 4; ++k) { const float keep = (c & 1) ? r8[4 + k] : r8[k], send = (c & 1) ? r8[k] : r8[4 + k]; r4[k] = keep + dpp_mov<0xB1>(send); }  \
    _Pragma("unroll") for (int k = 0; k < 2; ++k) { const float keep = (c & 2) ? r4[2 + k] : r4[k], send = (c & 2) ? r4[k] : r4[2 + k]; r2[k] = keep + dpp_mov<0x4E>(send); }  \
    *(f2v*)(PDs + (size_t)(tok) * 128) = (f2v){r2[0], r2[1]}; } while (0)
    if (t0 < M) { U_LOADE(eA, t0); U_ISSUE(dA, eA, hA0, hA1, t0); }
    if (t0 + step < M) U_LOADE(eA, t0 + step);
    for (int token = t0; token < M; token += 2 * step) {
      if (token + step < M) U_ISSUE(dB, eA, hB0, hB1, token + step);
      if (token + 2 * step < M) U_LOADE(eA, token + 2 * step);
      U_COMPUTE(dA, hA0, hA1, token);
      if (token + step >= M) break;
      if (token + 2 * step < M) U_ISSUE(dA, eA, hA0, hA1, token + 2 * step);
      if (token + 3 * step < M) U_LOADE(eA, token + 3 * step);
      U_COMPUTE(dB, hB0, hB1, token + step);
    }
#undef U_LOADE
#undef U_ISSUE
#undef U_COMPUTE
  }
}
PHASE void peer_w_phase(PP p, int layer, int M, int bid, int nblk) {
  const float* PD = (const float*)(p->ws + OFF_PD); const int* IDX = (const int*)(p->ws + OFF_IDX); const float* G = (const float*)(p->ws + OFF_G);
  const float* SU = (const float*)(p->ws + OFF_SU) + (size_t)layer * NEXP; const float* SV = (const float*)(p->ws + OFF_SV) + (size_t)layer * NEXP;
  float* W = (float*)(p->ws + OFF_W);
  const long total = (long)M * 128;
  for (long i = (long)bid * NTHR + get_tid(); i < total; i += (long)nblk * NTHR) {
    float s = 0.f;
#pragma unroll
    for (int k = 0; k < 8; ++k) s += PD[(size_t)k * MALL * 128 + i];
    const int e = IDX[i];
    W[i] = G[i] * gelu_exact(SU[e] * s) * SV[e];
  }
}
PHASE void peer_v_phase(PP p, int layer, int M, const XRole r, int bid, int nblk) {
  const int tid = get_tid(), wid = tid >> 6, lane = tid & 63, g = lane >> 3, c = lane & 7;
  const int* IDX = (const int*)(p->ws + OFF_IDX); const float* W = (const float*)(p->ws + OFF_W);
  const int t0 = r.rank * 8 + wid, step = r.cnt * 8;
  for (int s = r.lx; s < 8; s += r.nlx) {
    const __amdgpu_buffer_rsrc_t rs = __builtin_amdgcn_make_buffer_rsrc(uniform_ptr(p->ws + OFF_V8 + ((size_t)(layer * 8 + s) * NEXP) * 128), 0, NEXP * 128, 0x00020000);
    hf* OUTs = (hf*)(p->ws + OFF_Y) + s * 128 + c * 16 + 2 * g;
    int eA[16]; u4v dA[16], dB[16]; float wA[16], wB[16];
#define V_LOADE(E, tok) do { const i4v* ip_ = (const i4v*)(IDX + (size_t)(tok) * 128 + g * 16); _Pragma("unroll") for (int q = 0; q < 4; ++q) { const i4v t_ = ip_[q]; E[4 * q] = t_[0]; E[4 * q + 1] = t_[1]; E[4 * q + 2] = t_[2]; E[4 * q + 3] = t_[3]; } } while (0)
#define V_ISSUE(D, E, WW, tok) do { _Pragma("unroll") for (int i = 0; i < 16; ++i) D[i] = __builtin_amdgcn_raw_buffer_load_b128(rs, E[i] * 128 + c * 16, 0, 0); \
    const f4v* wp_ = (const f4v*)(W + (size_t)(tok) * 128 + g * 16); _Pragma("unroll") for (int q = 0; q < 4; ++q) { const f4v u_ = wp_[q]; WW[4 * q] = u_[0]; WW[4 * q + 1] = u_[1]; WW[4 * q + 2] = u_[2]; WW[4 * q + 3] = u_[3]; } } while (0)
#define V_COMPUTE(D, WW, tok) do { float acc[16];                                                                                                   \
    _Pragma("unroll") for (int j = 0; j < 16; ++j) acc[j] = 0.f;                                                                                     \
    _Pragma("unroll") for (int i = 0; i < 16; ++i) { float vf[16]; fp8x16_to_f32(D[i], vf);                                                          \
      _Pragma("unroll") for (int j = 0; j < 16; ++j) acc[j] = fmaf(WW[i], vf[j], acc[j]); }                                                          \
    float r8[8], r4[4], r2[2];                                                                                                                        \
    _Pragma("unroll") for (int k = 0; k < 8; ++k) { auto rr = __builtin_amdgcn_permlane32_swap(__float_as_uint(acc[k]), __float_as_uint(acc[8 + k]), false, false); r8[k] = __uint_as_float(rr[0]) + __uint_as_float(rr[1]); } \
    _Pragma("unroll") for (int k = 0; k < 4; ++k) { auto rr = __builtin_amdgcn_permlane16_swap(__float_as_uint(r8[k]), __float_as_uint(r8[4 + k]), false, false); r4[k] = __uint_as_float(rr[0]) + __uint_as_float(rr[1]); }   \
    _Pragma("unroll") for (int k = 0; k < 2; ++k) { const float keep = (g & 1) ? r4[2 + k] : r4[k], send = (g & 1) ? r4[k] : r4[2 + k]; r2[k] = keep + dpp_mov<0x128>(send); }                                                    \
    h2v o_; o_[0] = (hf)r2[0]; o_[1] = (hf)r2[1]; *(h2v*)(OUTs + (size_t)(tok) * 1024) = o_; } while (0)
    if (t0 < M) { V_LOADE(eA, t0); V_ISSUE(dA, eA, wA, t0); }
    if (t0 + step < M) V_LOADE(eA, t0 + step);
    for (int token = t0; token < M; token += 2 * step) {
      if (token + step < M) V_ISSUE(dB, eA, wB, token + step);
      if (token + 2 * step < M) V_LOADE(eA, token + 2 * step);
      V_COMPUTE(dA, wA, token);
      if (token + step >= M) break;
      if (token + 2 * step < M) V_ISSUE(dA, eA, wA, token + 2 * step);
      if (token + 3 * step < M) V_LOADE(eA, token + 3 * step);
      V_COMPUTE(dB, wB, token + step);
    }
#undef V_LOADE
#undef V_ISSUE
#undef V_COMPUTE
  }
}

DEV void transpose_tile(const TJob j, int tile, char* lds) {
  float* T = (float*)lds;
  const int tid = get_tid();
  const int ntn = j.Npad / 64, kt = tile / ntn, nt = tile - kt * ntn, k0 = kt * 64, n0 = nt * 64;
#pragma unroll
  for (int jj = 0; jj < 2; ++jj) {
    const int kl = (tid >> 4) + 32 * jj, nl = (tid & 15) * 4;
    f4v v = {0.f, 0.f, 0.f, 0.f};
    if (n0 + nl < j.N) v = *(const f4v*)(j.src + (size_t)(k0 + kl) * j.N + n0 + nl);
    const float gsc = j.gs ? j.gs[k0 + kl] : 1.f;
#pragma unroll
    for (int i = 0; i < 4; ++i) T[(nl + i) * 65 + kl] = v[i] * gsc;
  }
  __syncthreads();
  { const int nl = tid >> 3, kc = (tid & 7) * 8; h8v o;
#pragma unroll
    for (int i = 0; i < 8; ++i) o[i] = (hf)T[nl * 65 + kc + i];
    *(h8v*)(j.dst + (size_t)(n0 + nl) * j.K + k0 + kc) = o; }
  __syncthreads();
}
DEV void convert_f16(const float* __restrict__ src, hf* __restrict__ dst, long n8, int bid, int nblk) {
  for (long i = (long)bid * NTHR + get_tid(); i < n8; i += (long)nblk * NTHR) {
    const f4v a = *(const f4v*)(src + i * 8), b = *(const f4v*)(src + i * 8 + 4);
    h8v o = {(hf)a[0], (hf)a[1], (hf)a[2], (hf)a[3], (hf)b[0], (hf)b[1], (hf)b[2], (hf)b[3]};
    *(h8v*)(dst + i * 8) = o;
  }
}
PHASE void prologue_a(PP p, char* lds, int bid, int nblk) {
  const int tid = get_tid(), wid = tid >> 6, lane = tid & 63;
  {
    float* sin_ = (float*)lds;
    float* red = (float*)lds + 3072;
    for (int i = tid; i < 3072; i += NTHR) { const int v = i >> 10, k = i & 1023; const float x = v < 2 ? p->in[I_C][v * 1024 + k] : p->in[I_CCTX][k]; sin_[i] = silu(x); }
    __syncthreads();
    float* MOD = (float*)(p->ws + OFF_MOD);
    for (int it = bid; it < 4 * 96; it += nblk) {
      const int l = it / 96, cg = it - l * 96, col = cg * 64 + lane;
      const float* w = p->in[I_WMOD] + ((size_t)l * 1024 + wid * 128) * 6144 + col;
      float a0 = 0.f, a1 = 0.f, a2 = 0.f;
#pragma unroll 8
      for (int k = 0; k < 128; ++k) { const float wv = w[(size_t)k * 6144]; const int kk = wid * 128 + k; a0 += sin_[kk] * wv; a1 += sin_[1024 + kk] * wv; a2 += sin_[2048 + kk] * wv; }
      red[(wid * 3 + 0) * 64 + lane] = a0; red[(wid * 3 + 1) * 64 + lane] = a1; red[(wid * 3 + 2) * 64 + lane] = a2;
      __syncthreads();
      if (tid < 192) { const int v = tid >> 6, c = tid & 63; float s = p->in[I_BMOD][(size_t)l * 6144 + cg * 64 + c];
#pragma unroll
        for (int w8 = 0; w8 < 8; ++w8) s += red[(w8 * 3 + v) * 64 + c];
        MOD[((size_t)(l * 3 + v)) * 6144 + cg * 64 + c] = s; }
      __syncthreads();
    }
  }
  for (int it = bid; it < p->ntiles; it += nblk) {
    int jn = 0;
    for (int q = 1; q < p->njobs; ++q) if (it >= p->jobs[q].tile0) jn = q;
    TJob jb; jb.src = p->jobs[jn].src; jb.dst = p->jobs[jn].dst; jb.gs = p->jobs[jn].gs; jb.K = p->jobs[jn].K; jb.N = p->jobs[jn].N; jb.Npad = p->jobs[jn].Npad; jb.tile0 = p->jobs[jn].tile0;
    transpose_tile(jb, it - jb.tile0, lds);
  }
  convert_f16(p->in[I_EK1], (hf*)(p->ws + OFF_K1), (long)4 * 8 * 128 * 128 / 8, bid, nblk);
  convert_f16(p->in[I_EK2], (hf*)(p->ws + OFF_K2), (long)4 * 8 * 128 * 128 / 8, bid, nblk);
  for (int tb = 0; tb < 2; ++tb) {
    const float* src = p->in[tb ? I_EV : I_EU]; unsigned char* dst = (unsigned char*)(p->ws + (tb ? OFF_V8 : OFF_U8)); float* scl = (float*)(p->ws + (tb ? OFF_SV : OFF_SU));
    for (int row0 = (bid * 8 + wid) * 4; row0 < 4 * NEXP; row0 += nblk * 8 * 4) {
      f4v a[4][4];
#pragma unroll
      for (int rr = 0; rr < 4; ++rr)
#pragma unroll
        for (int k = 0; k < 4; ++k) a[rr][k] = __builtin_nontemporal_load((const f4v*)(src + (size_t)(row0 + rr) * 1024 + lane * 4 + k * 256));
#pragma unroll
      for (int rr = 0; rr < 4; ++rr) {
        const int row = row0 + rr; float mx = 0.f;
#pragma unroll
        for (int k = 0; k < 4; ++k) mx = fmaxf(mx, fmaxf(fmaxf(fabsf(a[rr][k][0]), fabsf(a[rr][k][1])), fmaxf(fabsf(a[rr][k][2]), fabsf(a[rr][k][3]))));
#pragma unroll
        for (int o = 32; o > 0; o >>= 1) mx = fmaxf(mx, __shfl_xor(mx, o));
        const float sc = fmaxf(mx, 1e-30f) * (1.f / 448.f), inv = 1.f / sc;
        const int layer = row >> 14, e = row & (NEXP - 1);
#pragma unroll
        for (int k = 0; k < 4; ++k) {
          int w = __builtin_amdgcn_cvt_pk_fp8_f32(a[rr][k][0] * inv, a[rr][k][1] * inv, 0, false); w = __builtin_amdgcn_cvt_pk_fp8_f32(a[rr][k][2] * inv, a[rr][k][3] * inv, w, true);
          const int col = k * 256 + lane * 4;
          *(int*)(dst + ((size_t)(layer * 8 + (col >> 7)) * NEXP + e) * 128 + (col & 127)) = w;
        }
        if (lane == 0) scl[row] = sc;
      }
    }
  }
  {
    float* cosT = (float*)(p->ws + OFF_ROPE); float* sinT = cosT + 8192 * 32;
    for (int i = bid * NTHR + tid; i < 8192 * 32; i += nblk * NTHR) {
      const int s = i >> 5, j = i & 31; const float fr = powf(10000.f, -(float)(j & 15) / 16.f);
      const float pos = (float)(j < 16 ? (s >> 6) : (s & 63)); const float ang = pos * fr;
      cosT[i] = cosf(ang); sinT[i] = sinf(ang);
    }
  }
}
PHASE void prologue_b(PP p, int bid, int nblk) {
  float* X = (float*)(p->ws + OFF_X); hf* H = (hf*)(p->ws + OFF_H);
  const long total = (long)MALL * 128;
  for (long idx = (long)bid * NTHR + get_tid(); idx < total; idx += (long)nblk * NTHR) {
    const int row = (int)(idx >> 7), c0 = (int)(idx & 127) * 8;
    const float* src = row < NTOK ? p->in[I_X] + (size_t)row * 1024 : p->in[I_CTX] + (size_t)(row - NTOK) * 1024;
    const f4v a = *(const f4v*)(src + c0), b = *(const f4v*)(src + c0 + 4);
    *(f4v*)(X + (size_t)row * 1024 + c0) = a; *(f4v*)(X + (size_t)row * 1024 + c0 + 4) = b;
    const float* sh = modp(p, 0, row, 0); const float* sc = modp(p, 0, row, 1);
    h8v o;
#pragma unroll
    for (int i = 0; i < 4; ++i) { o[i] = (hf)(a[i] * (1.f + sc[c0 + i]) + sh[c0 + i]); o[4 + i] = (hf)(b[i] * (1.f + sc[c0 + 4 + i]) + sh[c0 + 4 + i]); }
    *(h8v*)(H + (size_t)row * 1024 + c0) = o;
  }
}

constexpr int NSUB = 11;
constexpr int NPHASE = 2 + NSUB * DEPTH;
DEV void run_phase(PP p, int ph, char* lds, int bid, int nblk, bool dry, bool one_launch) {
  if (ph == 0) { prologue_a(p, lds, bid, nblk); return; }
  if (ph == 1) { prologue_b(p, bid, nblk); return; }
  const int layer = (ph - 2) / NSUB, sub = (ph - 2) - layer * NSUB, j = layer >> 1;
  const int M = layer < 2 ? MALL : NTOK;
  char* ws = p->ws;
  const float* cosT = (const float*)(ws + OFF_ROPE); const float* sinT = cosT + 8192 * 32;
  if (sub >= 4) {
    if (sub == 4) ln_phase(p, layer, 0, M, bid, nblk, dry);
    else if (sub == 5) { EpiStore e{(hf*)(ws + OFF_PQ), 2048, nullptr};
      gemm_phase<EpiStore>((const hf*)(ws + OFF_H), 1024, (const hf*)(ws + OFF_PEERWQ) + (size_t)layer * 2048 * 1024, 1024, M, 2048, 1024, 0, e, lds, bid, nblk, dry); }
    else if (sub == 6) topk_phase(p, layer, M, lds, bid, nblk);
    else if (sub == 7) peer_u_phase(p, layer, M, get_role(p, lds, bid, nblk, one_launch), bid, nblk);
    else if (sub == 8) peer_w_phase(p, layer, M, bid, nblk);
    else if (sub == 9) peer_v_phase(p, layer, M, get_role(p, lds, bid, nblk, one_launch), bid, nblk);
    else ln_phase(p, layer, 1, M, bid, nblk, dry);
    return;
  }
  if ((layer & 1) == 0) {
    if (sub == 0) { EpiZ e{(hf*)(ws + OFF_Z), (hf*)(ws + OFF_KR), cosT, sinT, (float*)(ws + OFF_RSSP)};
      gemm_phase<EpiZ>((const hf*)(ws + OFF_H), 1024, (const hf*)(ws + OFF_WIN) + (size_t)j * 768 * 1024, 1024, MALL, 768, 1024, 0, e, lds, bid, nblk, dry); }
    else if (sub == 1) {
      { EpiQ e{(hf*)(ws + OFF_Q), (hf*)(ws + OFF_QC), cosT, sinT, (const float*)(ws + OFF_RSSP)};
        gemm_phase<EpiQ>((const hf*)(ws + OFF_Z), 768, (const hf*)(ws + OFF_WUQ) + (size_t)j * 1536 * 384, 384, M, 1536, 384, 0, e, lds, bid, nblk, dry); }
      { EpiKV e{(hf*)(ws + OFF_K), (long)((OFF_V - OFF_K) / 2), (const float*)(ws + OFF_RSSP)};
        gemm_phase<EpiKV>((const hf*)(ws + OFF_Z) + 384, 768, (const hf*)(ws + OFF_WUKV) + (size_t)j * 2048 * 256, 256, MALL, 2048, 256, 0, e, lds, bid, nblk, dry); }
    }
    else if (sub == 2) attn_phase(p, layer == 0, lds, bid, nblk, dry);
    else { EpiStore e{(hf*)(ws + OFF_Y), 1024, nullptr};
      gemm_phase<EpiStore>((const hf*)(ws + OFF_ATT), 1024, (const hf*)(ws + OFF_WO) + (size_t)j * 1024 * 1024, 1024, M, 1024, 1024, 0, e, lds, bid, nblk, dry); }
  } else {
    if (sub == 0) { EpiStore e{(hf*)(ws + OFF_Z), 1024, nullptr};
      gemm_phase<EpiStore>((const hf*)(ws + OFF_H), 1024, (const hf*)(ws + OFF_PWIN) + (size_t)j * 1024 * 1024, 1024, M, 1024, 1024, 0, e, lds, bid, nblk, dry); }
    else if (sub == 1) pool_phase(p, M, bid, nblk);
    else if (sub == 2) { EpiStore e{(hf*)(ws + OFF_PQ), 1024, p->in[I_PSCALE] + (size_t)j * 1024};
      gemm_phase<EpiStore>((const hf*)(ws + OFF_ATT), 1024, (const hf*)(ws + OFF_PGRP) + (size_t)j * 1024 * 256, 256, M, 1024, 256, 256, e, lds, bid, nblk, dry); }
    else { EpiStore e{(hf*)(ws + OFF_Y), 1024, nullptr};
      gemm_phase<EpiStore>((const hf*)(ws + OFF_PQ), 1024, (const hf*)(ws + OFF_PWOUT) + (size_t)j * 1024 * 1024, 1024, M, 1024, 1024, 0, e, lds, bid, nblk, dry); }
  }
}


#define XB_TMO      128
#define XB_XCNT(j)  (256  + 64 * (j))
#define XB_XSUB(j)  (1280 + 64 * (j))
#define XB_XGEN(j)  (2304 + 64 * (j))
#define XB_TOP      3328
#define XB_TOPGEN   3392
#define XB_RANK(j)  (3456 + 32 * (j))
#define XCD_BAR_WORDS 4096
#define XB_SPIN_CAP (1u << 22)
#define LAS __attribute__((address_space(3)))
DEV unsigned xb_ld(unsigned* p)              { return __hip_atomic_load(p, __ATOMIC_RELAXED, __HIP_MEMORY_SCOPE_AGENT); }
DEV unsigned xb_add(unsigned* p, unsigned v) { return __hip_atomic_fetch_add(p, v, __ATOMIC_RELAXED, __HIP_MEMORY_SCOPE_AGENT); }
DEV unsigned xb_xcc_id() { return (unsigned)__builtin_amdgcn_s_getreg((3 << 11) | 20) & 0xFu; }
#define XB_SPIN(cond, bar) do { unsigned _sp = 0; while (cond) { __builtin_amdgcn_s_sleep(1); \
    if ((++_sp & 255u) == 0u) { if (xb_ld(&(bar)[XB_TMO])) break; if (_sp > XB_SPIN_CAP) { atomicAdd(&(bar)[XB_TMO], 1u); break; } } } } while (0)
struct XcdBarrier { unsigned* bar; unsigned x; volatile LAS unsigned* st; };
DEV XcdBarrier xcd_barrier_post(unsigned* bar, volatile LAS unsigned* st) {
  XcdBarrier b; b.bar = bar; b.x = xb_xcc_id(); b.st = st;
  if (__builtin_amdgcn_workitem_id_x() == 0) (void)xb_add(&bar[XB_XCNT(b.x)], 1u);
  return b;
}
DEV void xcd_barrier_complete(unsigned* bar, unsigned x, unsigned& nloc, unsigned& nx) {
  const unsigned G = gridDim.x * gridDim.y * gridDim.z;
  unsigned sum, cnt, mine, sp = 0u;
  for (;;) {
    sum = 0u; cnt = 0u; mine = 0u;
#pragma unroll
    for (unsigned j = 0; j < 16; ++j) { const unsigned c = xb_ld(&bar[XB_XCNT(j)]); sum += c; cnt += (c > 0u) ? 1u : 0u; mine = (j == x) ? c : mine; }
    if (sum == G) break;
    __builtin_amdgcn_s_sleep(1);
    if ((++sp & 255u) == 0u) { if (xb_ld(&bar[XB_TMO])) break; if (sp > XB_SPIN_CAP) { atomicAdd(&bar[XB_TMO], 1u); break; } }
  }
  nloc = mine > 0u ? mine : 1u; nx = cnt > 0u ? cnt : 1u;
}
DEV void xcd_barrier(const XcdBarrier& b) {
  asm volatile("s_waitcnt vmcnt(0)" ::: "memory");
  __syncthreads();
  if (__builtin_amdgcn_workitem_id_x() == 0) {
    unsigned* bar = b.bar;
    __builtin_amdgcn_s_waitcnt(0);
    unsigned nloc = b.st[0], nx = b.st[1];
    if (nloc == 0u) { xcd_barrier_complete(bar, b.x, nloc, nx); b.st[0] = nloc; b.st[1] = nx; }
    const unsigned old = xb_add(&bar[XB_XSUB(b.x)], 1u);
    const unsigned gen = old / nloc;
    if (old + 1u == (gen + 1u) * nloc) {
      __builtin_amdgcn_fence(__ATOMIC_RELEASE, "agent");
      asm volatile("s_waitcnt vmcnt(0)" ::: "memory");
      const unsigned og = xb_add(&bar[XB_TOP], 1u);
      const unsigned tg = og / nx;
      if (og + 1u == (tg + 1u) * nx) xb_add(&bar[XB_TOPGEN], 1u);
      else XB_SPIN(xb_ld(&bar[XB_TOPGEN]) == tg, bar);
      __builtin_amdgcn_fence(__ATOMIC_ACQUIRE, "agent");
      xb_add(&bar[XB_XGEN(b.x)], 1u);
      asm volatile("s_waitcnt vmcnt(0)" ::: "memory");
    } else {
      XB_SPIN(xb_ld(&bar[XB_XGEN(b.x)]) == gen, bar);
      __builtin_amdgcn_fence(__ATOMIC_ACQUIRE, "agent");
      asm volatile("s_waitcnt vmcnt(0)" ::: "memory");
    }
  }
  __syncthreads();
}

DEV PP get_params() { PP kp = (PP)__builtin_amdgcn_kernarg_segment_ptr(); asm volatile("" : "+s"(kp)); return kp; }
__global__ void __launch_bounds__(NTHR, 2) mk_kernel(Params p_in_kernarg, int ph_begin, int ph_end) {
  extern __shared__ __attribute__((aligned(16))) char lds[];
  volatile LAS unsigned* st = (volatile LAS unsigned*)(lds + LDS_TOTAL);
  if (__builtin_amdgcn_workitem_id_x() == 0) {
#pragma unroll
    for (int i = 0; i < CTL_WORDS; ++i) st[i] = 0u;
    if (ph_end - ph_begin > 1) { unsigned* bar = (unsigned*)(get_params()->ws + OFF_BAR); const unsigned x = xb_xcc_id(); st[3] = x; st[2] = xb_add(&bar[XB_RANK(x)], 1u); }
  }
  __syncthreads();
  if (ph_end - ph_begin > 1) (void)xcd_barrier_post((unsigned*)(get_params()->ws + OFF_BAR), st);
  for (int ph = ph_begin; ph < ph_end; ++ph) {
    const int reps = (ph == PROBE_PH) ? PROBE_N : 0;
    for (int rep = reps; rep >= 0; --rep) {
      int bid = blockIdx.x, nblk = gridDim.x; asm volatile("" : "+s"(bid), "+s"(nblk));
      run_phase(get_params(), ph, lds, bid, nblk, rep > 0, ph_end - ph_begin > 1);
      if (ph + 1 < ph_end || rep > 0) { if (ph == ph_begin && rep == 0) cg::this_grid().sync(); else { XcdBarrier xb; xb.bar = (unsigned*)(get_params()->ws + OFF_BAR); xb.x = xb_xcc_id(); xb.st = (volatile LAS unsigned*)(lds + LDS_TOTAL); xcd_barrier(xb); } }
    }
  }
}

static void add_job(Params& p, const float* src, hf* dst, const float* gs, int K, int N, int Npad) {
  TJob& j = p.jobs[p.njobs]; j.src = src; j.dst = dst; j.gs = gs; j.K = K; j.N = N; j.Npad = Npad; j.tile0 = p.ntiles;
  p.ntiles += (K / 64) * (Npad / 64); p.njobs++;
}
extern "C" void kernel_launch(void* const* d_in, const int* in_sizes, int n_in, void* d_out, int out_size, void* d_ws, size_t ws_size, hipStream_t stream) {
  static int grid_blocks = 0;
  if (!grid_blocks) {
    if (n_in != 23 || ws_size < WS_END) { fprintf(stderr, "kernel_launch: unexpected inputs (n_in %d, ws %zu < %zu)\n", n_in, ws_size, (size_t)WS_END); return; }
    if (hipFuncSetAttribute((const void*)mk_kernel, hipFuncAttributeMaxDynamicSharedMemorySize, LDS_TOTAL + 32) != hipSuccess) { fprintf(stderr, "kernel_launch: LDS attribute failed\n"); return; }
    int dev = 0, cus = 0, per_cu = 0;
    hipGetDevice(&dev); hipDeviceGetAttribute(&cus, hipDeviceAttributeMultiprocessorCount, dev);
    hipOccupancyMaxActiveBlocksPerMultiprocessor(&per_cu, mk_kernel, NTHR, LDS_TOTAL + 32);
    if (per_cu < 1) { fprintf(stderr, "kernel_launch: occupancy query returned %d\n", per_cu); return; }
    grid_blocks = cus;
  }
  Params p; memset(&p, 0, sizeof(p));
  for (int i = 0; i < 23; ++i) p.in[i] = (const float*)d_in[i];
  p.out = (float*)d_out; p.ws = (char*)d_ws;
  char* ws = (char*)d_ws;
  for (int j = 0; j < 2; ++j) {
    add_job(p, p.in[I_MWIN] + (size_t)j * 1024 * 704, (hf*)(ws + OFF_WIN) + (size_t)j * 768 * 1024, nullptr, 1024, 704, 768);
    add_job(p, p.in[I_MWUQ] + (size_t)j * 384 * 1536, (hf*)(ws + OFF_WUQ) + (size_t)j * 1536 * 384, p.in[I_MQN] + (size_t)j * 384, 384, 1536, 1536);
    add_job(p, p.in[I_MWUKV] + (size_t)j * 256 * 2048, (hf*)(ws + OFF_WUKV) + (size_t)j * 2048 * 256, p.in[I_MKVN] + (size_t)j * 256, 256, 2048, 2048);
    add_job(p, p.in[I_MWO] + (size_t)j * 1024 * 1024, (hf*)(ws + OFF_WO) + (size_t)j * 1024 * 1024, nullptr, 1024, 1024, 1024);
    add_job(p, p.in[I_PWIN] + (size_t)j * 1024 * 1024, (hf*)(ws + OFF_PWIN) + (size_t)j * 1024 * 1024, nullptr, 1024, 1024, 1024);
    add_job(p, p.in[I_PWOUT] + (size_t)j * 1024 * 1024, (hf*)(ws + OFF_PWOUT) + (size_t)j * 1024 * 1024, nullptr, 1024, 1024, 1024);
    for (int g = 0; g < 4; ++g)
      add_job(p, p.in[I_PGRP] + ((size_t)j * 4 + g) * 256 * 256, (hf*)(ws + OFF_PGRP) + ((size_t)j * 1024 + g * 256) * 256, nullptr, 256, 256, 256);
  }
  for (int l = 0; l < 4; ++l)
    add_job(p, p.in[I_EWQ] + (size_t)l * 1024 * 2048, (hf*)(ws + OFF_PEERWQ) + (size_t)l * 2048 * 1024, nullptr, 1024, 2048, 2048);
#if MK_ONE_LAUNCH
  hipMemsetAsync(ws + OFF_BAR, 0, 16384, stream);
  int b = 0, e = NPHASE; void* args[] = {&p, &b, &e};
  hipError_t err = hipLaunchCooperativeKernel((const void*)mk_kernel, dim3(grid_blocks), dim3(NTHR), args, LDS_TOTAL + 32, stream);
  if (err != hipSuccess) fprintf(stderr, "cooperative launch failed: %s\n", hipGetErrorString(err));
#else
  for (int ph = 0; ph < NPHASE; ++ph) hipLaunchKernelGGL(mk_kernel, dim3(grid_blocks), dim3(NTHR), LDS_TOTAL + 32, stream, p, ph, ph + 1);
#endif
}
```

Before: 5.024 ms.

## Add split-K mini GEMM for context rows, stage epilogue stores, halve PEER buffers

GEMM epilogues now stage results through LDS and write coalesced 16-byte rows. The small context-row tail of each GEMM is handed to a new split-K 32-row mini GEMM run by idle blocks, so it no longer takes full 256-row tiles. The QK^T inner loop now software-pipelines its LDS reads with explicit waitcnt. PEER expert indices become 16-bit, weights and partial sums become fp16, and the residual stream X is stored as fp16, with a vectorized prologue. Together these cut memory traffic and wasted tile work, at some precision risk and with extra LDS synchronisation in the mini path.

```diff
diff --git a/kernel.hip b/kernel.hip
--- a/kernel.hip
+++ b/kernel.hip
@@ -118,34 +118,47 @@
 
 
 DEV h4v pack4(float a, float b, float c, float d) { h4v t; t[0] = (hf)a; t[1] = (hf)b; t[2] = (hf)c; t[3] = (hf)d; return t; }
+DEV void stage_rows(char* stage, const float (&f)[2][16], int r32, int hi, hf* dst0, int stride) {
+  const int lane = r32 + 32 * hi;
+#pragma unroll
+  for (int ni = 0; ni < 2; ++ni)
+#pragma unroll
+    for (int g = 0; g < 4; ++g) *(h4v*)(stage + r32 * 144 + (ni * 32 + g * 8 + 4 * hi) * 2) = pack4(f[ni][4 * g], f[ni][4 * g + 1], f[ni][4 * g + 2], f[ni][4 * g + 3]);
+  asm volatile("s_waitcnt lgkmcnt(0)" ::: "memory");
+  hf* dst = dst0 + (size_t)(lane >> 3) * stride + (lane & 7) * 8;
+#pragma unroll
+  for (int i = 0; i < 4; ++i) { const h8v v = *(const h8v*)(stage + (i * 8 + (lane >> 3)) * 144 + (lane & 7) * 16); *(h8v*)(dst + (size_t)(i * 8) * stride) = v; }
+  asm volatile("s_waitcnt lgkmcnt(0)" ::: "memory");
+}
 struct EpiStore {
+  static constexpr bool MINI_OK = true;
   hf* out; int ldo; const float* cscale;
-  DEV void operator()(const f16v (&acc)[2][2], int m0, int n0, int wr, int wc, int r32, int hi, float*, char* stage) const {
-    const int cb = n0 + wc * 64 + 4 * hi, lane = r32 + 32 * hi;
+  template <int MI> DEV void operator()(const f16v (&acc)[2][MI], int m0, int n0, int wr, int wc, int r32, int hi, float*, char* stage) const {
+    const int cb = n0 + wc * 64 + 4 * hi;
     f4v cs[2][4];
 #pragma unroll
     for (int ni = 0; ni < 2; ++ni)
 #pragma unroll
       for (int g = 0; g < 4; ++g) { cs[ni][g] = (f4v){1.f, 1.f, 1.f, 1.f}; if (cscale) cs[ni][g] = *(const f4v*)(cscale + cb + ni * 32 + g * 8); }
 #pragma unroll
-    for (int mi = 0; mi < 2; ++mi) {
+    for (int mi = 0; mi < MI; ++mi) {
+      float f[2][16];
 #pragma unroll
       for (int ni = 0; ni < 2; ++ni)
 #pragma unroll
-        for (int g = 0; g < 4; ++g)
-          *(h4v*)(stage + r32 * 144 + (ni * 32 + g * 8 + 4 * hi) * 2) = pack4(acc[ni][mi][4 * g] * cs[ni][g][0], acc[ni][mi][4 * g + 1] * cs[ni][g][1], acc[ni][mi][4 * g + 2] * cs[ni][g][2], acc[ni][mi][4 * g + 3] * cs[ni][g][3]);
-      asm volatile("s_waitcnt lgkmcnt(0)" ::: "memory");
-      hf* dst = out + (size_t)(m0 + wr * 64 + mi * 32 + (lane >> 3)) * ldo + n0 + wc * 64 + (lane & 7) * 8;
-#pragma unroll
-      for (int i = 0; i < 4; ++i) { const h8v v = *(const h8v*)(stage + (i * 8 + (lane >> 3)) * 144 + (lane & 7) * 16); *(h8v*)(dst + (size_t)(i * 8) * ldo) = v; }
-      asm volatile("s_waitcnt lgkmcnt(0)" ::: "memory");
+        for (int r = 0; r < 16; ++r) f[ni][r] = acc[ni][mi][r] * cs[ni][r >> 2][r & 3];
+      stage_rows(stage, f, r32, hi, out + (size_t)(m0 + wr * 64 + mi * 32) * ldo + n0 + wc * 64, ldo);
     }
   }
 };
+DEV bool tile_is_x(int m0) { return m0 < NTOK; }
+DEV int tile_batch(int m0) { return m0 < NTOK ? (m0 >> 13) : ((m0 - NTOK) >> 8); }
+DEV int tile_t0(int m0) { return m0 < NTOK ? (m0 & 8191) : SEQ + ((m0 - NTOK) & 255); }
 struct EpiZ {
+  static constexpr bool MINI_OK = false;
   hf* Z; hf* KR; const float* cosT; const float* sinT; float* RSSP;
-  DEV void operator()(const f16v (&acc)[2][2], int m0, int n0, int wr, int wc, int r32, int hi, float* rsl, char*) const {
-    const int cb = n0 + wc * 64 + 4 * hi;
+  template <int MI> DEV void operator()(const f16v (&acc)[2][MI], int m0, int n0, int wr, int wc, int r32, int hi, float* rsl, char* stage) const {
+    static_assert(MI == 2, "EpiZ reduces its row statistics across the workgroup: full tiles only");
 #pragma unroll
     for (int mi = 0; mi < 2; ++mi) { float q = 0.f;
 #pragma unroll
@@ -156,78 +169,121 @@
       if (hi == 0) rsl[wc * 256 + wr * 64 + mi * 32 + r32] = q; }
     __syncthreads();
     { const int t = get_tid(); if (t < 256) RSSP[(size_t)(m0 + t) * 8 + (n0 >> 7)] = rsl[t] + rsl[256 + t]; }
+    const bool isx = tile_is_x(m0);
 #pragma unroll
     for (int mi = 0; mi < 2; ++mi) {
-      const int row = m0 + wr * 64 + mi * 32 + r32;
-      hf* dst = Z + (size_t)row * 768 + cb;
+      const int lr = wr * 64 + mi * 32;
+      float f[2][16];
 #pragma unroll
       for (int ni = 0; ni < 2; ++ni)
 #pragma unroll
-        for (int g = 0; g < 4; ++g) *(h4v*)(dst + ni * 32 + g * 8) = pack4(acc[ni][mi][4 * g], acc[ni][mi][4 * g + 1], acc[ni][mi][4 * g + 2], acc[ni][mi][4 * g + 3]);
+        for (int r = 0; r < 16; ++r) f[ni][r] = acc[ni][mi][r];
+      stage_rows(stage, f, r32, hi, Z + (size_t)(m0 + lr) * 768 + n0 + wc * 64, 768);
       if (n0 + wc * 64 == 640) {
-        int bt; const bool rope = row < NTOK; const int s = row & 8191;
-        if (rope) bt = (row >> 13) * TKV + s; else { const int rr = row - NTOK; bt = (rr >> 8) * TKV + SEQ + (rr & 255); }
-        hf* d = KR + (size_t)bt * 64 + 4 * hi;
-#pragma unroll
-        for (int g = 0; g < 4; ++g) {
-          f4v c = {1.f, 1.f, 1.f, 1.f}, sn = {0.f, 0.f, 0.f, 0.f};
-          if (rope) { c = *(const f4v*)(cosT + s * 32 + g * 8 + 4 * hi); sn = *(const f4v*)(sinT + s * 32 + g * 8 + 4 * hi); }
-          float o1[4], o2[4];
-#pragma unroll
-          for (int i = 0; i < 4; ++i) { const float x1 = acc[0][mi][4 * g + i], x2 = acc[1][mi][4 * g + i]; o1[i] = x1 * c[i] - x2 * sn[i]; o2[i] = x1 * sn[i] + x2 * c[i]; }
-          *(h4v*)(d + g * 8) = pack4(o1[0], o1[1], o1[2], o1[3]); *(h4v*)(d + 32 + g * 8) = pack4(o2[0], o2[1], o2[2], o2[3]);
-        }
+        if (isx) { const int s = (m0 + lr + r32) & 8191;
+#pragma unroll
+          for (int g = 0; g < 4; ++g) { const f4v c = *(const f4v*)(cosT + s * 32 + g * 8 + 4 * hi), sn = *(const f4v*)(sinT + s * 32 + g * 8 + 4 * hi);
+#pragma unroll
+            for (int i = 0; i < 4; ++i) { const float x1 = acc[0][mi][4 * g + i], x2 = acc[1][mi][4 * g + i]; f[0][4 * g + i] = x1 * c[i] - x2 * sn[i]; f[1][4 * g + i] = x1 * sn[i] + x2 * c[i]; } } }
+        stage_rows(stage, f, r32, hi, KR + ((size_t)tile_batch(m0) * TKV + tile_t0(m0) + lr) * 64, 64);
       }
     }
   }
 };
 struct EpiQ {
+  static constexpr bool MINI_OK = true;
   hf* Q; hf* Qc; const float* cosT; const float* sinT; const float* RSSP;
-  DEV void operator()(const f16v (&acc)[2][2], int m0, int n0, int wr, int wc, int r32, int hi, float*, char*) const {
+  template <int MI> DEV void operator()(const f16v (&acc)[2][MI], int m0, int n0, int wr, int wc, int r32, int hi, float*, char* stage) const {
     const int cc = (n0 + wc * 64) >> 6, head = cc / 3, part = cc - head * 3;
-#pragma unroll
-    for (int mi = 0; mi < 2; ++mi) {
-      const int lr = wr * 64 + mi * 32 + r32, row = m0 + lr; const float* pp = RSSP + (size_t)row * 8; const float sc = rsqrtf((pp[0] + pp[1] + pp[2]) * (1.f / 384.f) + RMS_EPS);
-      hf* dst; const bool rope = (part == 2) && (row < NTOK); const int s = row & 8191;
-      if (row < NTOK) dst = Q + ((size_t)((row >> 13) * NH + head) * SEQ + s) * DK;
-      else { const int rr = row - NTOK; dst = Qc + ((size_t)((rr >> 8) * NH + head) * CTXL + (rr & 255)) * DK; }
-      dst += part * 64 + 4 * hi;
-#pragma unroll
-      for (int g = 0; g < 4; ++g) {
-        f4v c = {1.f, 1.f, 1.f, 1.f}, sn = {0.f, 0.f, 0.f, 0.f};
-        if (rope) { c = *(const f4v*)(cosT + s * 32 + g * 8 + 4 * hi); sn = *(const f4v*)(sinT + s * 32 + g * 8 + 4 * hi); }
-        float o1[4], o2[4];
-#pragma unroll
-        for (int i = 0; i < 4; ++i) { const float x1 = acc[0][mi][4 * g + i] * sc, x2 = acc[1][mi][4 * g + i] * sc; o1[i] = x1 * c[i] - x2 * sn[i]; o2[i] = x1 * sn[i] + x2 * c[i]; }
-        *(h4v*)(dst + g * 8) = pack4(o1[0], o1[1], o1[2], o1[3]); *(h4v*)(dst + 32 + g * 8) = pack4(o2[0], o2[1], o2[2], o2[3]);
+    const bool isx = tile_is_x(m0); const int b = tile_batch(m0);
+    hf* base = isx ? Q + ((size_t)(b * NH + head) * SEQ + (m0 & 8191)) * DK : Qc + ((size_t)(b * NH + head) * CTXL + ((m0 - NTOK) & 255)) * DK;
+#pragma unroll
+    for (int mi = 0; mi < MI; ++mi) {
+      const int lr = wr * 64 + mi * 32, row = m0 + lr + r32; const float* pp = RSSP + (size_t)row * 8; const float sc = rsqrtf((pp[0] + pp[1] + pp[2]) * (1.f / 384.f) + RMS_EPS);
+      float f[2][16];
+      if (part == 2 && isx) { const int s = row & 8191;
+#pragma unroll
+        for (int g = 0; g < 4; ++g) { const f4v c = *(const f4v*)(cosT + s * 32 + g * 8 + 4 * hi), sn = *(const f4v*)(sinT + s * 32 + g * 8 + 4 * hi);
+#pragma unroll
+          for (int i = 0; i < 4; ++i) { const float x1 = acc[0][mi][4 * g + i] * sc, x2 = acc[1][mi][4 * g + i] * sc; f[0][4 * g + i] = x1 * c[i] - x2 * sn[i]; f[1][4 * g + i] = x1 * sn[i] + x2 * c[i]; } }
+      } else {
+#pragma unroll
+        for (int ni = 0; ni < 2; ++ni)
+#pragma unroll
+          for (int r = 0; r < 16; ++r) f[ni][r] = acc[ni][mi][r] * sc;
       }
+      stage_rows(stage, f, r32, hi, base + (size_t)lr * DK + part * 64, DK);
     }
   }
 };
 struct EpiKV {
+  static constexpr bool MINI_OK = true;
   hf* Kb; long voff; const float* RSSP;
-  DEV void operator()(const f16v (&acc)[2][2], int m0, int n0, int wr, int wc, int r32, int hi, float*, char*) const {
+  template <int MI> DEV void operator()(const f16v (&acc)[2][MI], int m0, int n0, int wr, int wc, int r32, int hi, float*, char* stage) const {
     const int cc = (n0 + wc * 64) >> 6, head = cc >> 2, part = cc & 3;
-    hf* basep = Kb + (part >= 2 ? voff : 0l) + (part & 1) * 64 + 4 * hi;
-#pragma unroll
-    for (int mi = 0; mi < 2; ++mi) {
-      const int lr = wr * 64 + mi * 32 + r32, row = m0 + lr; const float* pp = RSSP + (size_t)row * 8; const float sc = rsqrtf((pp[3] + pp[4]) * (1.f / 256.f) + RMS_EPS);
-      int b, t;
-      if (row < NTOK) { b = row >> 13; t = row & 8191; } else { const int rr = row - NTOK; b = rr >> 8; t = SEQ + (rr & 255); }
-      hf* d = basep + ((size_t)(b * NH + head) * TKV + t) * 128;
+    hf* base = Kb + (part >= 2 ? voff : 0l) + ((size_t)(tile_batch(m0) * NH + head) * TKV + tile_t0(m0)) * 128 + (part & 1) * 64;
+#pragma unroll
+    for (int mi = 0; mi < MI; ++mi) {
+      const int lr = wr * 64 + mi * 32, row = m0 + lr + r32; const float* pp = RSSP + (size_t)row * 8; const float sc = rsqrtf((pp[3] + pp[4]) * (1.f / 256.f) + RMS_EPS);
+      float f[2][16];
 #pragma unroll
       for (int ni = 0; ni < 2; ++ni)
 #pragma unroll
-        for (int g = 0; g < 4; ++g) *(h4v*)(d + ni * 32 + g * 8) = pack4(acc[ni][mi][4 * g] * sc, acc[ni][mi][4 * g + 1] * sc, acc[ni][mi][4 * g + 2] * sc, acc[ni][mi][4 * g + 3] * sc);
+        for (int r = 0; r < 16; ++r) f[ni][r] = acc[ni][mi][r] * sc;
+      stage_rows(stage, f, r32, hi, base + (size_t)lr * 128, 128);
     }
   }
 };
 
 template <class Epi>
-PHASE void gemm_phase(const hf* A, int lda, const hf* Bt, int ldb, int M, int N, int K, int group_k, const Epi& epi, char* lds, int bid, int nblk, bool dry) {
+DEV void gemm_mini(const hf* A, int lda, const hf* Bt, int ldb, int N, int K, int group_k, const Epi& epi, char* lds, int bid, int nblk, int mini0, int mini1) {
+  if constexpr (Epi::MINI_OK) {
+  if (mini1 <= mini0) return;
+  const int tid = get_tid(), wid = tid >> 6, lane = tid & 63, r32 = lane & 31, hi = lane >> 5;
+  char* stage = lds + 2 * LDS_A_BYTES + 8192;
+  float* part = (float*)lds;
+  const int ncb = N >> 6, items = ((mini1 - mini0) >> 5) * ncb, kw = K >> 3;
+  for (int it = bid; it < items; it += nblk) {
+    const int rb = it / ncb, cbk = it - rb * ncb, r0 = mini0 + rb * 32, c0 = cbk * 64;
+    const hf* Ap = A + (group_k ? (c0 / group_k) * group_k : 0) + (size_t)(r0 + r32) * lda + hi * 8 + wid * kw;
+    const hf* B0 = Bt + (size_t)(c0 + r32) * ldb + hi * 8 + wid * kw; const hf* B1 = B0 + (size_t)32 * ldb;
+    f16v acc[2][1];
+#pragma unroll
+    for (int r = 0; r < 16; ++r) { acc[0][0][r] = 0.f; acc[1][0][r] = 0.f; }
+#define MINI_K(NS) do { h8v a_[NS], b0_[NS], b1_[NS];                                                                                             \
+      _Pragma("unroll") for (int ks = 0; ks < NS; ++ks) { a_[ks] = *(const h8v*)(Ap + ks * 16); b0_[ks] = *(const h8v*)(B0 + ks * 16); b1_[ks] = *(const h8v*)(B1 + ks * 16); } \
+      _Pragma("unroll") for (int ks = 0; ks < NS; ++ks) { acc[0][0] = __builtin_amdgcn_mfma_f32_32x32x16_f16(b0_[ks], a_[ks], acc[0][0], 0, 0, 0);                           \
+                                                          acc[1][0] = __builtin_amdgcn_mfma_f32_32x32x16_f16(b1_[ks], a_[ks], acc[1][0], 0, 0, 0); } } while (0)
+    if (kw == 128) MINI_K(8); else if (kw == 48) MINI_K(3); else MINI_K(2);
+#undef MINI_K
+#pragma unroll
+    for (int ni = 0; ni < 2; ++ni)
+#pragma unroll
+      for (int r = 0; r < 16; ++r) part[(wid * 32 + ni * 16 + r) * 64 + lane] = acc[ni][0][r];
+    __syncthreads();
+    { float* red = part + 8 * 32 * 64;
+#pragma unroll
+      for (int v = 0; v < 4; ++v) { const int idx = wid * 4 + v; float sacc = 0.f;
+#pragma unroll
+        for (int w = 0; w < 8; ++w) sacc += part[(w * 32 + idx) * 64 + lane];
+        red[idx * 64 + lane] = sacc; }
+      __syncthreads();
+      if (wid == 0) {
+#pragma unroll
+        for (int ni = 0; ni < 2; ++ni)
+#pragma unroll
+          for (int r = 0; r < 16; ++r) acc[ni][0][r] = red[(ni * 16 + r) * 64 + lane];
+        epi.template operator()<1>(acc, r0, c0, 0, 0, r32, hi, (float*)(lds + LDS_RS_OFF), stage);
+      }
+    }
+    __syncthreads();
+  }
+  }
+}
+template <class Epi>
+PHASE void gemm_phase(const hf* A, int lda, const hf* Bt, int ldb, int M, int N, int K, int group_k, const Epi& epi, char* lds, int bid, int nblk, bool dry, int mini0 = 0, int mini1 = 0) {
   const int ntn = N / G_BN, ntm = M / G_BM, x = bid & 7, nx8 = nblk >> 3;
   const int myM = (ntm - x + 7) >> 3, nitems = myM * ntn;
-  if (bid >= nx8 * 8) return;
   const int tid = get_tid(), wid = tid >> 6, lane = tid & 63, r32 = lane & 31, hi = lane >> 5;
   const int wr = wid >> 1, wc = wid & 1;
   char* As = lds; char* Bs = lds + G_STAGES * LDS_A_BYTES;
@@ -241,7 +297,7 @@
 #define G_ISSUE(buf, ko) do { if (dry && PROBE_MODE == 2) break; _Pragma("unroll") for (int j = 0; j < 4; ++j) glds16(ag[j] + (ko), adst + (buf) * LDS_A_BYTES + j * 1024); \
     _Pragma("unroll") for (int j = 0; j < 2; ++j) glds16(bg[j] + (ko), bdst + (buf) * LDS_B_BYTES + j * 1024); } while (0)
   int li = bid >> 3;
-  if (li >= nitems) return;
+  if (bid >= nx8 * 8 || li >= nitems) { gemm_mini<Epi>(A, lda, Bt, ldb, N, K, group_k, epi, lds, bid, nblk, mini0, mini1); return; }
   int m0, n0;
   { const int q = li / ntn, nt = li - q * ntn; m0 = (x + 8 * q) * G_BM; n0 = nt * G_BN; }
   G_PTRS(m0, n0); G_ISSUE(0, 0); if (nk > 1) G_ISSUE(1, G_BK);
@@ -303,6 +359,7 @@
 #undef G_PTRS
 #undef G_ISSUE
   __syncthreads();
+  gemm_mini<Epi>(A, lda, Bt, ldb, N, K, group_k, epi, lds, bid, nblk, mini0, mini1);
 }
 
 constexpr int SHM_V = 64 * DV * 2, SHM_K = 64 * DK * 2;
@@ -457,22 +514,68 @@
 
 constexpr int AK_SLOT = 24576, AV_SLOT = 16384, A_RING = 3;
 constexpr int A_VOFF = A_RING * AK_SLOT, A_WOFF = A_VOFF + A_RING * AV_SLOT, A_QOFF = A_WOFF + 2048;
-DEV void qkt2(f16v& p0, f16v& p1, const int (&kb)[4], const h8v* qr, const char* qrl) {
+template <int OFF> DEV h8v ldsr16(int a) { h8v r; asm volatile("ds_read_b128 %0, %1 offset:%2" : "=&v"(r) : "v"(a), "i"(OFF) : "memory"); return r; }
+template <int D0> DEV void qk_issue(h8v& ka, h8v& kbv, const int (&kb)[4]) { ka = ldsr16<(D0 >> 2) * 8192>(kb[D0 & 3]); kbv = ldsr16<(D0 >> 2) * 8192 + 4096>(kb[D0 & 3]); }
+template <int D0> DEV void qk_step(f16v& p0, f16v& p1, h8v (&k0)[3], h8v (&k1)[3], const int (&kb)[4], const h8v* qr) {
+  if constexpr (D0 + 2 < 12) qk_issue<D0 + 2>(k0[(D0 + 2) % 3], k1[(D0 + 2) % 3], kb);
+  constexpr int N = (D0 + 2 < 12) ? 4 : (D0 + 1 < 12 ? 2 : 0);
+  asm volatile("s_waitcnt lgkmcnt(%0)" :: "i"(N) : "memory"); SBAR();
+  p0 = __builtin_amdgcn_mfma_f32_32x32x16_f16(k0[D0 % 3], qr[D0], p0, 0, 0, 0);
+  p1 = __builtin_amdgcn_mfma_f32_32x32x16_f16(k1[D0 % 3], qr[D0], p1, 0, 0, 0);
+  SBAR();
+}
+DEV void qkt2(f16v& p0, f16v& p1, const int (&kb)[4], const h8v* qr, const char*) {
+  static_assert(NQL == 0, "qkt2 keeps all twelve q fragments in registers");
 #pragma unroll
   for (int r = 0; r < 16; ++r) { p0[r] = 0.f; p1[r] = 0.f; }
+  h8v k0[3], k1[3];
+  asm volatile("s_waitcnt lgkmcnt(0)" ::: "memory"); SBAR();
+  qk_issue<0>(k0[0], k1[0], kb); qk_issue<1>(k0[1], k1[1], kb);
   __builtin_amdgcn_s_setprio(1);
-#pragma unroll
-  for (int d0 = 0; d0 < 12; ++d0) {
-    const char* kp = (const char*)(uintptr_t)0;
-    (void)kp;
-    const int a = kb[d0 & 3] + (d0 >> 2) * 8192;
-    const h8v b0 = *reinterpret_cast<const __attribute__((address_space(3))) h8v*>((unsigned)a);
-    const h8v b1 = *reinterpret_cast<const __attribute__((address_space(3))) h8v*>((unsigned)(a + 4096));
-    const h8v q = d0 < 12 - NQL ? qr[d0 < 12 - NQL ? d0 : 0] : *reinterpret_cast<const h8v*>(qrl + (d0 - (12 - NQL)) * 1024);
-    p0 = __builtin_amdgcn_mfma_f32_32x32x16_f16(b0, q, p0, 0, 0, 0);
-    p1 = __builtin_amdgcn_mfma_f32_32x32x16_f16(b1, q, p1, 0, 0, 0);
-  }
+  qk_step<0>(p0, p1, k0, k1, kb, qr); qk_step<1>(p0, p1, k0, k1, kb, qr); qk_step<2>(p0, p1, k0, k1, kb, qr); qk_step<3>(p0, p1, k0, k1, kb, qr);
+  qk_step<4>(p0, p1, k0, k1, kb, qr); qk_step<5>(p0, p1, k0, k1, kb, qr); qk_step<6>(p0, p1, k0, k1, kb, qr); qk_step<7>(p0, p1, k0, k1, kb, qr);
+  qk_step<8>(p0, p1, k0, k1, kb, qr); qk_step<9>(p0, p1, k0, k1, kb, qr); qk_step<10>(p0, p1, k0, k1, kb, qr); qk_step<11>(p0, p1, k0, k1, kb, qr);
   __builtin_amdgcn_s_setprio(0);
+}
+DEV unsigned pk2h(float a, float b) { return cvtpk(a, b); }
+#define PK4S(P, BASE, OUT) do { unsigned a0 = cvtpk(P[BASE + 0], P[BASE + 1]), a1 = cvtpk(P[BASE + 2], P[BASE + 3]);   \
+    unsigned b0 = cvtpk(P[BASE + 4], P[BASE + 5]), b1 = cvtpk(P[BASE + 6], P[BASE + 7]);                              \
+    auto r0 = __builtin_amdgcn_permlane32_swap(a0, b0, false, false); auto r1 = __builtin_amdgcn_permlane32_swap(a1, b1, false, false); \
+    u4v w = {r0[0], r1[0], r0[1], r1[1]}; OUT = *reinterpret_cast<h8v*>(&w); } while (0)
+template <int S> DEV void fsm_slice(f16v& P0, f16v& P1, float& ps, float alpha, float& l_reg, h8v& pa0, h8v& pa1, h8v& pa2, h8v& pa3) {
+  if constexpr (S < 8) { P1[2 * S] = __builtin_amdgcn_exp2f(P1[2 * S]); P1[2 * S + 1] = __builtin_amdgcn_exp2f(P1[2 * S + 1]); }
+  if constexpr (S == 0) ps = (P0[0] + P0[1]) + (P0[2] + P0[3]);
+  if constexpr (S >= 1 && S < 4) ps += (P0[4 * S] + P0[4 * S + 1]) + (P0[4 * S + 2] + P0[4 * S + 3]);
+  if constexpr (S == 4 || S == 5) ps += (P1[4 * (S - 4)] + P1[4 * (S - 4) + 1]) + (P1[4 * (S - 4) + 2] + P1[4 * (S - 4) + 3]);
+  if constexpr (S == 6) PK4S(P0, 0, pa0);
+  if constexpr (S == 7) PK4S(P0, 8, pa1);
+  if constexpr (S == 8) { ps += (P1[8] + P1[9]) + (P1[10] + P1[11]); PK4S(P1, 0, pa2); }
+  if constexpr (S == 9) { ps += (P1[12] + P1[13]) + (P1[14] + P1[15]); PK4S(P1, 8, pa3); }
+  if constexpr (S == 10) { auto rr = __builtin_amdgcn_permlane32_swap(__float_as_uint(ps), __float_as_uint(ps), false, false);
+    l_reg = l_reg * alpha + (__uint_as_float(rr[0]) + __uint_as_float(rr[1])); }
+}
+template <int D0, class DmaF> DEV void qkf_step(f16v& p0, f16v& p1, h8v (&k0)[3], h8v (&k1)[3], const int (&kb)[4], const h8v* qr,
+                                    f16v& P0, f16v& P1, float& ps, float alpha, float& l_reg, h8v& pa0, h8v& pa1, h8v& pa2, h8v& pa3, const DmaF& dma) {
+  if constexpr (D0 + 2 < 12) qk_issue<D0 + 2>(k0[(D0 + 2) % 3], k1[(D0 + 2) % 3], kb);
+  constexpr int N = (D0 + 2 < 12) ? 4 : (D0 + 1 < 12 ? 2 : 0);
+  asm volatile("s_waitcnt lgkmcnt(%0)" :: "i"(N) : "memory"); SBAR();
+  p0 = __builtin_amdgcn_mfma_f32_32x32x16_f16(k0[D0 % 3], qr[D0], p0, 0, 0, 0);
+  SBAR();
+  fsm_slice<D0>(P0, P1, ps, alpha, l_reg, pa0, pa1, pa2, pa3);
+  SBAR();
+  p1 = __builtin_amdgcn_mfma_f32_32x32x16_f16(k1[D0 % 3], qr[D0], p1, 0, 0, 0);
+  SBAR();
+  if constexpr (D0 >= 1 && D0 <= 5) { dma(D0 - 1); SBAR(); }
+}
+template <class DmaF> DEV void qk_fsm(f16v& p0, f16v& p1, const int (&kb)[4], const h8v* qr, f16v& P0, f16v& P1, float alpha, float& l_reg, h8v& pa0, h8v& pa1, h8v& pa2, h8v& pa3, const DmaF& dma) {
+#pragma unroll
+  for (int r = 0; r < 16; ++r) { p0[r] = 0.f; p1[r] = 0.f; }
+  h8v k0[3], k1[3]; float ps = 0.f;
+  asm volatile("s_waitcnt lgkmcnt(0)" ::: "memory"); SBAR();
+  qk_issue<0>(k0[0], k1[0], kb); qk_issue<1>(k0[1], k1[1], kb);
+#define QKF(D) qkf_step<D>(p0, p1, k0, k1, kb, qr, P0, P1, ps, alpha, l_reg, pa0, pa1, pa2, pa3, dma)
+  QKF(0); QKF(1); QKF(2); QKF(3); QKF(4); QKF(5); QKF(6); QKF(7); QKF(8); QKF(9); QKF(10); QKF(11);
+#undef QKF
 }
 DEV void attn_body_dma(const hf* __restrict__ Qb, const hf* __restrict__ Kh, const hf* __restrict__ Rh, const hf* __restrict__ Vh, hf* __restrict__ Ob, int seq, char* lds, bool dry) {
   const int tid = get_tid(), wid = tid >> 6, lane = tid & 63, r32 = lane & 31, hi = lane >> 5;
@@ -508,32 +611,33 @@
 #define A_NEXT(s_) ((s_) == 2 ? 0 : (s_) + 1)
   f16v pA0, pA1, pB0, pB1; float mnA, mnB, alA, alB; h8v pa0, pa1, pa2, pa3; const int NT = seq / 64;
   int kb[4];
+  int dt = -1, dsl = 0;
+  auto dma_piece = [&](int i) { if (dt < 0 || (dry && PROBE_MODE == 6)) return; const size_t ko_ = (size_t)dt * 64; char* kd_ = kdst + dsl * AK_SLOT; char* vd_ = vdst + dsl * AV_SLOT;
+    if (i == 0) glds16(sk0 + ko_ * 128, kd_); else if (i == 1) glds16(sk1 + ko_ * 128, kd_ + 8192); else if (i == 2) glds16(sk2 + ko_ * 64, kd_ + 16384);
+    else if (i == 3) glds16(sv0 + ko_ * 128, vd_); else glds16(sv1 + ko_ * 128, vd_ + 1024); };
   A_DMA(0, 0); A_DMA(1, 1);
   __syncthreads();
   A_KB(0); qkt2(pA0, pA1, kb, qr, qrl); partialSM(pA0, pA1, m_reg, mnA, alA, dry);
-  if (2 < NT) A_DMA(2, 2);
+  if (2 < NT) { dt = 2; dsl = 2; }
   int sc = 1;
   for (int j = 1; j + 1 < NT; j += 2) {
     { const int sp = sc == 0 ? 2 : sc - 1;
-      SBAR(); A_KB(sc); qkt2(pB0, pB1, kb, qr, qrl);
-      finishSM(pA0, pA1, alA, l_reg, pa0, pa1, pa2, pa3, dry); SBAR();
+      SBAR(); A_KB(sc); qk_fsm(pB0, pB1, kb, qr, pA0, pA1, alA, l_reg, pa0, pa1, pa2, pa3, dma_piece); SBAR();
       if (!(dry && PROBE_MODE == 4)) pv_d0(o, vb0 + sp * AV_SLOT, pa0, pa1, pa2, pa3);
       partialSM(pB0, pB1, m_reg, mnB, alB, dry);
       __syncthreads();
-      if (j + 2 < NT) A_DMA(sp, j + 2);
+      dt = (j + 2 < NT) ? j + 2 : -1; dsl = sp;
       RESC2(alB); sc = A_NEXT(sc); }
     { const int sp = sc == 0 ? 2 : sc - 1;
-      SBAR(); A_KB(sc); qkt2(pA0, pA1, kb, qr, qrl);
-      finishSM(pB0, pB1, alB, l_reg, pa0, pa1, pa2, pa3, dry); SBAR();
+      SBAR(); A_KB(sc); qk_fsm(pA0, pA1, kb, qr, pB0, pB1, alB, l_reg, pa0, pa1, pa2, pa3, dma_piece); SBAR();
       if (!(dry && PROBE_MODE == 4)) pv_d0(o, vb0 + sp * AV_SLOT, pa0, pa1, pa2, pa3);
       partialSM(pA0, pA1, m_reg, mnA, alA, dry);
       __syncthreads();
-      if (j + 3 < NT) A_DMA(sp, j + 3);
+      dt = (j + 3 < NT) ? j + 3 : -1; dsl = sp;
       RESC2(alA); sc = A_NEXT(sc); }
   }
   { const int sp = sc == 0 ? 2 : sc - 1;
-    SBAR(); A_KB(sc); qkt2(pB0, pB1, kb, qr, qrl);
-    finishSM(pA0, pA1, alA, l_reg, pa0, pa1, pa2, pa3, dry); SBAR();
+    SBAR(); A_KB(sc); qk_fsm(pB0, pB1, kb, qr, pA0, pA1, alA, l_reg, pa0, pa1, pa2, pa3, dma_piece); SBAR();
     if (!(dry && PROBE_MODE == 4)) pv_d0(o, vb0 + sp * AV_SLOT, pa0, pa1, pa2, pa3);
     partialSM(pB0, pB1, m_reg, mnB, alB, dry);
     RESC2(alB);
@@ -571,7 +675,7 @@
   }
 }
 
-DEV void ln_row(float (&v)[16], int lane, const float* lg, const float* lb, float* xo, hf* ho, const float* sc, const float* sh) {
+DEV void ln_row(float (&v)[16], int lane, const float* lg, const float* lb, float* xo, hf* xh, hf* ho, const float* sc, const float* sh) {
   float s = 0.f;
 #pragma unroll
   for (int i = 0; i < 16; ++i) s += v[i];
@@ -587,6 +691,10 @@
 #pragma unroll
     for (int i = 0; i < 8; ++i) xn[i] = (v[hh * 8 + i] - mean) * rstd * lg[c0 + i] + lb[c0 + i];
     if (xo) { *(f4v*)(xo + c0) = (f4v){xn[0], xn[1], xn[2], xn[3]}; *(f4v*)(xo + c0 + 4) = (f4v){xn[4], xn[5], xn[6], xn[7]}; }
+    if (xh) { h8v t;
+#pragma unroll
+      for (int i = 0; i < 8; ++i) t[i] = (hf)xn[i];
+      *(h8v*)(xh + c0) = t; }
     if (ho) { h8v t;
 #pragma unroll
       for (int i = 0; i < 8; ++i) t[i] = (hf)(xn[i] * (1.f + sc[c0 + i]) + sh[c0 + i]);
@@ -597,25 +705,34 @@
 
 PHASE void ln_phase(PP p, int layer, int which, int M, int bid, int nblk, bool dry) {
   const int wid = get_tid() >> 6, lane = get_tid() & 63;
-  float* X = (float*)(p->ws + OFF_X); const hf* Y = (const hf*)(p->ws + OFF_Y); hf* H = (hf*)(p->ws + OFF_H);
+  hf* X = (hf*)(p->ws + OFF_X); const hf* Y = (const hf*)(p->ws + OFF_Y); hf* H = (hf*)(p->ws + OFF_H);
   const float* lg = p->in[I_LNG] + (size_t)(layer * 2 + which) * 1024; const float* lb = p->in[I_LNB] + (size_t)(layer * 2 + which) * 1024;
   const bool last = which == 1 && layer == DEPTH - 1;
-  for (int row = bid * 8 + wid; row < M; row += nblk * 8) {
-    const float* gate = modp(p, layer, row, which ? 5 : 2);
-    const float* shn = which ? modp(p, last ? layer : layer + 1, row, 0) : modp(p, layer, row, 3);
-    const float* scn = which ? modp(p, last ? layer : layer + 1, row, 1) : modp(p, layer, row, 4);
-    float v[16];
-#pragma unroll
-    for (int hh = 0; hh < 2; ++hh) {
-      const int c0 = hh * 512 + lane * 8;
-      const f4v x0 = *(const f4v*)(X + (size_t)row * 1024 + c0), x1 = *(const f4v*)(X + (size_t)row * 1024 + c0 + 4);
-      const h8v y = *(const h8v*)(Y + (size_t)row * 1024 + c0);
-#pragma unroll
-      for (int i = 0; i < 4; ++i) { v[hh * 8 + i] = ALPHA * x0[i] + gate[c0 + i] * (float)y[i]; v[hh * 8 + 4 + i] = ALPHA * x1[i] + gate[c0 + 4 + i] * (float)y[4 + i]; }
-    }
-    float* xo = dry ? (float*)(p->ws + OFF_PD) + (size_t)row * 1024 : (last ? p->out + (size_t)row * 1024 : X + (size_t)row * 1024);
-    hf* ho = dry ? (hf*)(p->ws + OFF_Z) + (size_t)row * 1024 : (last ? (hf*)nullptr : H + (size_t)row * 1024);
-    ln_row(v, lane, lg, lb, xo, ho, scn, shn);
+  const int rstep = nblk * 8;
+  for (int row0 = bid * 8 + wid; row0 < M; row0 += 2 * rstep) {
+    const int row1 = row0 + rstep; const bool has1 = row1 < M; const int r1 = has1 ? row1 : row0;
+    h8v xv[2][2], yv[2][2];
+#pragma unroll
+    for (int hh = 0; hh < 2; ++hh) { const int c0 = hh * 512 + lane * 8;
+      xv[0][hh] = *(const h8v*)(X + (size_t)row0 * 1024 + c0); yv[0][hh] = *(const h8v*)(Y + (size_t)row0 * 1024 + c0);
+      xv[1][hh] = *(const h8v*)(X + (size_t)r1 * 1024 + c0); yv[1][hh] = *(const h8v*)(Y + (size_t)r1 * 1024 + c0); }
+#pragma unroll
+    for (int k = 0; k < 2; ++k) {
+      const int row = k ? row1 : row0;
+      if (k == 1 && !has1) break;
+      const float* gate = modp(p, layer, row, which ? 5 : 2);
+      const float* shn = which ? modp(p, last ? layer : layer + 1, row, 0) : modp(p, layer, row, 3);
+      const float* scn = which ? modp(p, last ? layer : layer + 1, row, 1) : modp(p, layer, row, 4);
+      float v[16];
+#pragma unroll
+      for (int hh = 0; hh < 2; ++hh) { const int c0 = hh * 512 + lane * 8;
+#pragma unroll
+        for (int i = 0; i < 8; ++i) v[hh * 8 + i] = ALPHA * (float)xv[k][hh][i] + gate[c0 + i] * (float)yv[k][hh][i]; }
+      float* xo = (last && !dry) ? p->out + (size_t)row * 1024 : (float*)nullptr;
+      hf* xh = dry ? (hf*)(p->ws + OFF_PD) + (size_t)row * 1024 : (last ? (hf*)nullptr : X + (size_t)row * 1024);
+      hf* ho = dry ? (hf*)(p->ws + OFF_Z) + (size_t)row * 1024 : (last ? (hf*)nullptr : H + (size_t)row * 1024);
+      ln_row(v, lane, lg, lb, xo, xh, ho, scn, shn);
+    }
   }
 }
 
@@ -694,7 +811,7 @@
 PHASE void topk_phase(PP p, int layer, int M, char* lds, int bid, int nblk) {
   const int tid = get_tid(), wid = tid >> 6, lane = tid & 63, r32 = lane & 31, hi = lane >> 5;
   const hf* PQ = (const hf*)(p->ws + OFF_PQ);
-  int* IDX = (int*)(p->ws + OFF_IDX); float* G = (float*)(p->ws + OFF_G);
+  unsigned short* IDX = (unsigned short*)(p->ws + OFF_IDX); float* G = (float*)(p->ws + OFF_G);
   const int h = bid & 7, nper = nblk >> 3;
   char* Klds = lds;
   unsigned char* lut = (unsigned char*)lds + 65536 + wid * 2048 + lane * 32;
@@ -783,12 +900,12 @@
     const float rden = 1.f / den;
     asm volatile("s_waitcnt lgkmcnt(0)" ::: "memory");
     if (hi == 0) {
-      int* ip = IDX + (size_t)token * 128 + h * 16; float* gp = G + (size_t)token * 128 + h * 16;
+      unsigned short* ip = IDX + (size_t)token * 128 + h * 16; float* gp = G + (size_t)token * 128 + h * 16;
 #pragma unroll
       for (int i = 0; i < 16; ++i) {
         const unsigned id = T[i] & 0xFFu; const int a = id >> 4, b = id & 15;
         const int i1 = lut[a], i2 = lut[16 + b];
-        ip[i] = i1 * 128 + i2; gp[i] = sv[i] * rden;
+        ip[i] = (unsigned short)(i1 * 128 + i2); gp[i] = sv[i] * rden;
       }
     }
   }
@@ -821,15 +938,15 @@
 template <int CTRL> DEV float dpp_mov(float v) { return __builtin_bit_cast(float, __builtin_amdgcn_update_dpp(0, __builtin_bit_cast(int, v), CTRL, 0xF, 0xF, true)); }
 PHASE void peer_u_phase(PP p, int layer, int M, const XRole r, int bid, int nblk) {
   const int tid = get_tid(), wid = tid >> 6, lane = tid & 63, g = lane >> 3, c = lane & 7;
-  const hf* H = (const hf*)(p->ws + OFF_H); const int* IDX = (const int*)(p->ws + OFF_IDX);
+  const hf* H = (const hf*)(p->ws + OFF_H); const unsigned short* IDX = (const unsigned short*)(p->ws + OFF_IDX);
   const int t0 = r.rank * 8 + wid, step = r.cnt * 8;
   const int slot_out = g * 16 + ((c & 4) ? 8 : 0) + ((c & 1) ? 4 : 0) + ((c & 2) ? 2 : 0);
   for (int s = r.lx; s < 8; s += r.nlx) {
     const __amdgpu_buffer_rsrc_t rs = __builtin_amdgcn_make_buffer_rsrc(uniform_ptr(p->ws + OFF_U8 + ((size_t)(layer * 8 + s) * NEXP) * 128), 0, NEXP * 128, 0x00020000);
-    float* PDs = (float*)(p->ws + OFF_PD) + (size_t)s * MALL * 128 + slot_out;
+    hf* PDs = (hf*)(p->ws + OFF_PD) + (size_t)s * MALL * 128 + slot_out;
     const hf* Hs = H + s * 128 + c * 16;
     int eA[16]; u4v dA[16], dB[16]; h8v hA0, hA1, hB0, hB1;
-#define U_LOADE(E, tok) do { const i4v* ip_ = (const i4v*)(IDX + (size_t)(tok) * 128 + g * 16); _Pragma("unroll") for (int q = 0; q < 4; ++q) { const i4v t_ = ip_[q]; E[4 * q] = t_[0]; E[4 * q + 1] = t_[1]; E[4 * q + 2] = t_[2]; E[4 * q + 3] = t_[3]; } } while (0)
+#define U_LOADE(E, tok) do { const u4v* ip_ = (const u4v*)(IDX + (size_t)(tok) * 128 + g * 16); _Pragma("unroll") for (int q = 0; q < 2; ++q) { const u4v t_ = ip_[q]; _Pragma("unroll") for (int k = 0; k < 4; ++k) { E[8 * q + 2 * k] = (int)(t_[k] & 0xFFFFu); E[8 * q + 2 * k + 1] = (int)(t_[k] >> 16); } } } while (0)
 #define U_ISSUE(D, E, H0, H1, tok) do { _Pragma("unroll") for (int i = 0; i < 16; ++i) D[i] = __builtin_amdgcn_raw_buffer_load_b128(rs, E[i] * 128 + c * 16, 0, 0); \
     H0 = *(const h8v*)(Hs + (size_t)(tok) * 1024); H1 = *(const h8v*)(Hs + (size_t)(tok) * 1024 + 8); } while (0)
 #define U_COMPUTE(D, H0, H1, tok) do { const h2v* hp0_ = (const h2v*)&H0; const h2v* hp1_ = (const h2v*)&H1; float pd[16];                        \
@@ -842,7 +959,7 @@
     _Pragma("unroll") for (int k = 0; k < 8; ++k) { const float keep = (c & 4) ? pd[8 + k] : pd[k], send = (c & 4) ? pd[k] : pd[8 + k]; r8[k] = keep + dpp_mov<0x141>(send); } \
     _Pragma("unroll") for (int k = 0; k < 4; ++k) { const float keep = (c & 1) ? r8[4 + k] : r8[k], send = (c & 1) ? r8[k] : r8[4 + k]; r4[k] = keep + dpp_mov<0xB1>(send); }  \
     _Pragma("unroll") for (int k = 0; k < 2; ++k) { const float keep = (c & 2) ? r4[2 + k] : r4[k], send = (c & 2) ? r4[k] : r4[2 + k]; r2[k] = keep + dpp_mov<0x4E>(send); }  \
-    *(f2v*)(PDs + (size_t)(tok) * 128) = (f2v){r2[0], r2[1]}; } while (0)
+    h2v pdo_; pdo_[0] = (hf)(r2[0] * 0.0625f); pdo_[1] = (hf)(r2[1] * 0.0625f); *(h2v*)(PDs + (size_t)(tok) * 128) = pdo_; } while (0)
     if (t0 < M) { U_LOADE(eA, t0); U_ISSUE(dA, eA, hA0, hA1, t0); }
     if (t0 + step < M) U_LOADE(eA, t0 + step);
     for (int token = t0; token < M; token += 2 * step) {
@@ -860,29 +977,35 @@
   }
 }
 PHASE void peer_w_phase(PP p, int layer, int M, int bid, int nblk) {
-  const float* PD = (const float*)(p->ws + OFF_PD); const int* IDX = (const int*)(p->ws + OFF_IDX); const float* G = (const float*)(p->ws + OFF_G);
+  const hf* PD = (const hf*)(p->ws + OFF_PD); const unsigned short* IDX = (const unsigned short*)(p->ws + OFF_IDX); const float* G = (const float*)(p->ws + OFF_G);
   const float* SU = (const float*)(p->ws + OFF_SU) + (size_t)layer * NEXP; const float* SV = (const float*)(p->ws + OFF_SV) + (size_t)layer * NEXP;
-  float* W = (float*)(p->ws + OFF_W);
-  const long total = (long)M * 128;
-  for (long i = (long)bid * NTHR + get_tid(); i < total; i += (long)nblk * NTHR) {
-    float s = 0.f;
-#pragma unroll
-    for (int k = 0; k < 8; ++k) s += PD[(size_t)k * MALL * 128 + i];
-    const int e = IDX[i];
-    W[i] = G[i] * gelu_exact(SU[e] * s) * SV[e];
+  hf* W = (hf*)(p->ws + OFF_W);
+  const long total = (long)M * 128 / 8;
+  for (long i8 = (long)bid * NTHR + get_tid(); i8 < total; i8 += (long)nblk * NTHR) {
+    const long i = i8 * 8;
+    float s[8] = {0, 0, 0, 0, 0, 0, 0, 0};
+#pragma unroll
+    for (int k = 0; k < 8; ++k) { const h8v v = *(const h8v*)(PD + (size_t)k * MALL * 128 + i);
+#pragma unroll
+      for (int j = 0; j < 8; ++j) s[j] += (float)v[j]; }
+    const u4v ev = *(const u4v*)(IDX + i); const f4v g0 = *(const f4v*)(G + i), g1 = *(const f4v*)(G + i + 4);
+    h8v w;
+#pragma unroll
+    for (int j = 0; j < 8; ++j) { const int e = (int)((ev[j >> 1] >> (16 * (j & 1))) & 0xFFFFu); const float g = j < 4 ? g0[j & 3] : g1[j & 3]; w[j] = (hf)(g * gelu_exact(SU[e] * 16.f * s[j]) * SV[e]); }
+    *(h8v*)(W + i) = w;
   }
 }
 PHASE void peer_v_phase(PP p, int layer, int M, const XRole r, int bid, int nblk) {
   const int tid = get_tid(), wid = tid >> 6, lane = tid & 63, g = lane >> 3, c = lane & 7;
-  const int* IDX = (const int*)(p->ws + OFF_IDX); const float* W = (const float*)(p->ws + OFF_W);
+  const unsigned short* IDX = (const unsigned short*)(p->ws + OFF_IDX); const hf* W = (const hf*)(p->ws + OFF_W);
   const int t0 = r.rank * 8 + wid, step = r.cnt * 8;
   for (int s = r.lx; s < 8; s += r.nlx) {
     const __amdgpu_buffer_rsrc_t rs = __builtin_amdgcn_make_buffer_rsrc(uniform_ptr(p->ws + OFF_V8 + ((size_t)(layer * 8 + s) * NEXP) * 128), 0, NEXP * 128, 0x00020000);
     hf* OUTs = (hf*)(p->ws + OFF_Y) + s * 128 + c * 16 + 2 * g;
     int eA[16]; u4v dA[16], dB[16]; float wA[16], wB[16];
-#define V_LOADE(E, tok) do { const i4v* ip_ = (const i4v*)(IDX + (size_t)(tok) * 128 + g * 16); _Pragma("unroll") for (int q = 0; q < 4; ++q) { const i4v t_ = ip_[q]; E[4 * q] = t_[0]; E[4 * q + 1] = t_[1]; E[4 * q + 2] = t_[2]; E[4 * q + 3] = t_[3]; } } while (0)
+#define V_LOADE(E, tok) do { const u4v* ip_ = (const u4v*)(IDX + (size_t)(tok) * 128 + g * 16); _Pragma("unroll") for (int q = 0; q < 2; ++q) { const u4v t_ = ip_[q]; _Pragma("unroll") for (int k = 0; k < 4; ++k) { E[8 * q + 2 * k] = (int)(t_[k] & 0xFFFFu); E[8 * q + 2 * k + 1] = (int)(t_[k] >> 16); } } } while (0)
 #define V_ISSUE(D, E, WW, tok) do { _Pragma("unroll") for (int i = 0; i < 16; ++i) D[i] = __builtin_amdgcn_raw_buffer_load_b128(rs, E[i] * 128 + c * 16, 0, 0); \
-    const f4v* wp_ = (const f4v*)(W + (size_t)(tok) * 128 + g * 16); _Pragma("unroll") for (int q = 0; q < 4; ++q) { const f4v u_ = wp_[q]; WW[4 * q] = u_[0]; WW[4 * q + 1] = u_[1]; WW[4 * q + 2] = u_[2]; WW[4 * q + 3] = u_[3]; } } while (0)
+    const h8v* wp_ = (const h8v*)(W + (size_t)(tok) * 128 + g * 16); _Pragma("unroll") for (int q = 0; q < 2; ++q) { const h8v u_ = wp_[q]; _Pragma("unroll") for (int k = 0; k < 8; ++k) WW[8 * q + k] = (float)u_[k]; } } while (0)
 #define V_COMPUTE(D, WW, tok) do { float acc[16];                                                                                                   \
     _Pragma("unroll") for (int j = 0; j < 16; ++j) acc[j] = 0.f;                                                                                     \
     _Pragma("unroll") for (int i = 0; i < 16; ++i) { float vf[16]; fp8x16_to_f32(D[i], vf);                                                          \
@@ -1004,18 +1127,22 @@
   }
 }
 PHASE void prologue_b(PP p, int bid, int nblk) {
-  float* X = (float*)(p->ws + OFF_X); hf* H = (hf*)(p->ws + OFF_H);
-  const long total = (long)MALL * 128;
-  for (long idx = (long)bid * NTHR + get_tid(); idx < total; idx += (long)nblk * NTHR) {
-    const int row = (int)(idx >> 7), c0 = (int)(idx & 127) * 8;
-    const float* src = row < NTOK ? p->in[I_X] + (size_t)row * 1024 : p->in[I_CTX] + (size_t)(row - NTOK) * 1024;
-    const f4v a = *(const f4v*)(src + c0), b = *(const f4v*)(src + c0 + 4);
-    *(f4v*)(X + (size_t)row * 1024 + c0) = a; *(f4v*)(X + (size_t)row * 1024 + c0 + 4) = b;
-    const float* sh = modp(p, 0, row, 0); const float* sc = modp(p, 0, row, 1);
-    h8v o;
-#pragma unroll
-    for (int i = 0; i < 4; ++i) { o[i] = (hf)(a[i] * (1.f + sc[c0 + i]) + sh[c0 + i]); o[4 + i] = (hf)(b[i] * (1.f + sc[c0 + 4 + i]) + sh[c0 + 4 + i]); }
-    *(h8v*)(H + (size_t)row * 1024 + c0) = o;
+  hf* X = (hf*)(p->ws + OFF_X); hf* H = (hf*)(p->ws + OFF_H);
+  const long total = (long)MALL * 128, stride = (long)nblk * NTHR;
+  for (long idx0 = (long)bid * NTHR + get_tid(); idx0 < total; idx0 += 4 * stride) {
+    f4v a[4], b[4];
+#pragma unroll
+    for (int k = 0; k < 4; ++k) { const long idx = idx0 + k * stride; const long ii = idx < total ? idx : idx0; const int row = (int)(ii >> 7), c0 = (int)(ii & 127) * 8;
+      const float* src = row < NTOK ? p->in[I_X] + (size_t)row * 1024 : p->in[I_CTX] + (size_t)(row - NTOK) * 1024;
+      a[k] = *(const f4v*)(src + c0); b[k] = *(const f4v*)(src + c0 + 4); }
+#pragma unroll
+    for (int k = 0; k < 4; ++k) { const long idx = idx0 + k * stride; if (idx >= total) break; const int row = (int)(idx >> 7), c0 = (int)(idx & 127) * 8;
+      { h8v xv = {(hf)a[k][0], (hf)a[k][1], (hf)a[k][2], (hf)a[k][3], (hf)b[k][0], (hf)b[k][1], (hf)b[k][2], (hf)b[k][3]}; *(h8v*)(X + (size_t)row * 1024 + c0) = xv; }
+      const float* sh = modp(p, 0, row, 0); const float* sc = modp(p, 0, row, 1);
+      h8v o;
+#pragma unroll
+      for (int i = 0; i < 4; ++i) { o[i] = (hf)(a[k][i] * (1.f + sc[c0 + i]) + sh[c0 + i]); o[4 + i] = (hf)(b[k][i] * (1.f + sc[c0 + 4 + i]) + sh[c0 + 4 + i]); }
+      *(h8v*)(H + (size_t)row * 1024 + c0) = o; }
   }
 }
 
@@ -1044,21 +1171,21 @@
       gemm_phase<EpiZ>((const hf*)(ws + OFF_H), 1024, (const hf*)(ws + OFF_WIN) + (size_t)j * 768 * 1024, 1024, MALL, 768, 1024, 0, e, lds, bid, nblk, dry); }
     else if (sub == 1) {
       { EpiQ e{(hf*)(ws + OFF_Q), (hf*)(ws + OFF_QC), cosT, sinT, (const float*)(ws + OFF_RSSP)};
-        gemm_phase<EpiQ>((const hf*)(ws + OFF_Z), 768, (const hf*)(ws + OFF_WUQ) + (size_t)j * 1536 * 384, 384, M, 1536, 384, 0, e, lds, bid, nblk, dry); }
+        gemm_phase<EpiQ>((const hf*)(ws + OFF_Z), 768, (const hf*)(ws + OFF_WUQ) + (size_t)j * 1536 * 384, 384, NTOK, 1536, 384, 0, e, lds, bid, nblk, dry, NTOK, M); }
       { EpiKV e{(hf*)(ws + OFF_K), (long)((OFF_V - OFF_K) / 2), (const float*)(ws + OFF_RSSP)};
-        gemm_phase<EpiKV>((const hf*)(ws + OFF_Z) + 384, 768, (const hf*)(ws + OFF_WUKV) + (size_t)j * 2048 * 256, 256, MALL, 2048, 256, 0, e, lds, bid, nblk, dry); }
+        gemm_phase<EpiKV>((const hf*)(ws + OFF_Z) + 384, 768, (const hf*)(ws + OFF_WUKV) + (size_t)j * 2048 * 256, 256, NTOK, 2048, 256, 0, e, lds, bid, nblk, dry, NTOK, MALL); }
     }
     else if (sub == 2) attn_phase(p, layer == 0, lds, bid, nblk, dry);
     else { EpiStore e{(hf*)(ws + OFF_Y), 1024, nullptr};
-      gemm_phase<EpiStore>((const hf*)(ws + OFF_ATT), 1024, (const hf*)(ws + OFF_WO) + (size_t)j * 1024 * 1024, 1024, M, 1024, 1024, 0, e, lds, bid, nblk, dry); }
+      gemm_phase<EpiStore>((const hf*)(ws + OFF_ATT), 1024, (const hf*)(ws + OFF_WO) + (size_t)j * 1024 * 1024, 1024, NTOK, 1024, 1024, 0, e, lds, bid, nblk, dry, NTOK, M); }
   } else {
     if (sub == 0) { EpiStore e{(hf*)(ws + OFF_Z), 1024, nullptr};
-      gemm_phase<EpiStore>((const hf*)(ws + OFF_H), 1024, (const hf*)(ws + OFF_PWIN) + (size_t)j * 1024 * 1024, 1024, M, 1024, 1024, 0, e, lds, bid, nblk, dry); }
+      gemm_phase<EpiStore>((const hf*)(ws + OFF_H), 1024, (const hf*)(ws + OFF_PWIN) + (size_t)j * 1024 * 1024, 1024, NTOK, 1024, 1024, 0, e, lds, bid, nblk, dry, NTOK, M); }
     else if (sub == 1) pool_phase(p, M, bid, nblk);
     else if (sub == 2) { EpiStore e{(hf*)(ws + OFF_PQ), 1024, p->in[I_PSCALE] + (size_t)j * 1024};
-      gemm_phase<EpiStore>((const hf*)(ws + OFF_ATT), 1024, (const hf*)(ws + OFF_PGRP) + (size_t)j * 1024 * 256, 256, M, 1024, 256, 256, e, lds, bid, nblk, dry); }
+      gemm_phase<EpiStore>((const hf*)(ws + OFF_ATT), 1024, (const hf*)(ws + OFF_PGRP) + (size_t)j * 1024 * 256, 256, NTOK, 1024, 256, 256, e, lds, bid, nblk, dry, NTOK, M); }
     else { EpiStore e{(hf*)(ws + OFF_Y), 1024, nullptr};
-      gemm_phase<EpiStore>((const hf*)(ws + OFF_PQ), 1024, (const hf*)(ws + OFF_PWOUT) + (size_t)j * 1024 * 1024, 1024, M, 1024, 1024, 0, e, lds, bid, nblk, dry); }
+      gemm_phase<EpiStore>((const hf*)(ws + OFF_PQ), 1024, (const hf*)(ws + OFF_PWOUT) + (size_t)j * 1024 * 1024, 1024, NTOK, 1024, 1024, 0, e, lds, bid, nblk, dry, NTOK, M); }
   }
 }
 
```

New measurement: 4.684 ms. -6.8%, faster.
